# Optimization experiments

Measured on AMD Instinct MI355X. Metric: run time of the kernel, lower is better.

Reference implementation:

```python
"""One layer of a hybrid streaming-encoder trunk (post-LN DeepNorm + adaLN conditioning).

Inputs:  x (BATCH, SEQ, D_MODEL) float32 residual stream, c (BATCH, D_MODEL) float32
         per-sequence conditioning vector, plus per-layer parameters stacked on a
         leading DEPTH axis.
Output:  (BATCH, SEQ, D_MODEL).

Per layer:
  mod = silu(c) W_ada + b_ada -> shift/scale/gate for the mixer and the FFN sub-layer
  u   = LN(x) * (1 + scale1) + shift1
  z   = u W_in  (one combined projection; columns -> FoX q|k|v|forget logits,
                 pooling channels, two branch gates)
  A   = forgetting attention (FoX), per-head data-dependent decay, per-frame causal
  P   = multi-scale trailing mean pooling (windows 2,4,8,16) minus token,
        per-group linear map, per-channel scale
  m   = (sigmoid(gA) * A W_a + sigmoid(gP) * P) W_out
  x   = LN1(alpha * x + gate1 * m)
  u   = LN(x) * (1 + scale2) + shift2
  x   = LN2(alpha * x + gate2 * SwiGLU(u))
"""
import jax, jax.numpy as jnp
from jax import lax

D_MODEL = 4096
BATCH = 1
SEQ = 8192
DEPTH = 1


FOX_HEAD_DIM = 128
FOX_WIDTH = D_MODEL // 2
FOX_HEADS = FOX_WIDTH // FOX_HEAD_DIM
Q_BLOCK = 128

POOL_WINDOWS = (2, 4, 8, 16)
POOL_GROUPS = len(POOL_WINDOWS)
POOL_WIDTH = D_MODEL // 2
POOL_GROUP_DIM = POOL_WIDTH // POOL_GROUPS
POOL_OUT_GROUP = D_MODEL // POOL_GROUPS

N_BRANCHES = 2
IN_COLS = 3 * FOX_WIDTH + FOX_HEADS + POOL_WIDTH + N_BRANCHES * D_MODEL

FFN_HIDDEN = -(-(8 * D_MODEL) // (3 * 256)) * 256

ALPHA = (2 * DEPTH) ** 0.25
BETA = (8 * DEPTH) ** -0.25
LN_EPS = 1e-5


def _layer_norm(x, gain=None, bias=None):
    xf = x.astype(jnp.float32)
    mu = jnp.mean(xf, axis=-1, keepdims=True)
    var = jnp.mean(jnp.square(xf - mu), axis=-1, keepdims=True)
    y = (xf - mu) * lax.rsqrt(var + LN_EPS)
    if gain is not None:
        y = y * gain.astype(jnp.float32) + bias.astype(jnp.float32)
    return y.astype(x.dtype)


def _fox_attention(q, k, v, fcum):
    """Forgetting attention. q,k,v: (B,S,H,Dh); fcum: (B,S,H) float32 inclusive
    cumulative sum of log forget gates. logit[t,s] = q_t.k_s/sqrt(Dh) + fcum[t] - fcum[s],
    s <= t. Swept over 128-query blocks. Returns (B,S,H*Dh)."""
    B, S, H, Dh = q.shape
    nb = S // Q_BLOCK
    scale = Dh ** -0.5
    kh = k.transpose(0, 2, 1, 3)
    vh = v.transpose(0, 2, 1, 3)
    fk = fcum.transpose(0, 2, 1)
    qb = q.reshape(B, nb, Q_BLOCK, H, Dh).transpose(1, 0, 3, 2, 4)
    fq = fk.reshape(B, H, nb, Q_BLOCK).transpose(2, 0, 1, 3)
    k_pos = jnp.arange(S)

    def one_block(args):
        q_blk, fq_blk, blk = args
        q_pos = blk * Q_BLOCK + jnp.arange(Q_BLOCK)
        logits = jnp.einsum('bhqd,bhkd->bhqk', q_blk, kh).astype(jnp.float32) * scale
        logits = logits + (fq_blk[..., :, None] - fk[..., None, :])
        mask = k_pos[None, :] <= q_pos[:, None]
        logits = jnp.where(mask, logits, -jnp.inf)
        probs = jax.nn.softmax(logits, axis=-1)
        return jnp.einsum('bhqk,bhkd->bhqd', probs.astype(vh.dtype), vh)

    out = lax.map(one_block, (qb, fq, jnp.arange(nb)))
    return out.transpose(1, 0, 3, 2, 4).reshape(B, S, H * Dh)


def _multiscale_pool(p, w_pool, pool_scale):
    """p: (B,S,POOL_WIDTH). Group g takes the trailing mean over POOL_WINDOWS[g]
    frames (cumulative-sum form, count excludes padding) minus the token itself,
    then a per-group linear map to POOL_OUT_GROUP and a per-channel scale.
    Returns (B,S,D_MODEL)."""
    B, S, _ = p.shape
    pg = p.reshape(B, S, POOL_GROUPS, POOL_GROUP_DIM).astype(jnp.float32)
    csum = jnp.cumsum(pg, axis=1)
    t = jnp.arange(S)
    outs = []
    for g, w in enumerate(POOL_WINDOWS):
        cg = csum[:, :, g]
        lag = jnp.pad(cg, ((0, 0), (w, 0), (0, 0)))[:, :S]
        cnt = jnp.minimum(t + 1, w).astype(jnp.float32)[None, :, None]
        outs.append((cg - lag) / cnt - pg[:, :, g])
    pooled = jnp.stack(outs, axis=2).astype(p.dtype)
    y = jnp.einsum('bsgc,gce->bsge', pooled, w_pool).reshape(B, S, D_MODEL)
    return y * pool_scale


def _token_mixer(u, w_in, b_forget, w_attn_out, w_pool, pool_scale, w_out):
    B, S, _ = u.shape
    z = u @ w_in
    F, H = FOX_WIDTH, FOX_HEADS
    o1 = 3 * F
    o2 = o1 + H
    o3 = o2 + POOL_WIDTH
    o4 = o3 + D_MODEL
    q = z[..., 0:F].reshape(B, S, H, FOX_HEAD_DIM)
    k = z[..., F:2 * F].reshape(B, S, H, FOX_HEAD_DIM)
    v = z[..., 2 * F:o1].reshape(B, S, H, FOX_HEAD_DIM)
    f_logit = z[..., o1:o2].astype(jnp.float32) + b_forget.astype(jnp.float32)
    p = z[..., o2:o3]
    gate_a = jax.nn.sigmoid(z[..., o3:o4])
    gate_p = jax.nn.sigmoid(z[..., o4:])

    fcum = jnp.cumsum(jax.nn.log_sigmoid(f_logit), axis=1)
    y_a = _fox_attention(q, k, v, fcum) @ w_attn_out
    y_p = _multiscale_pool(p, w_pool, pool_scale)
    return (gate_a * y_a + gate_p * y_p) @ w_out


def _swiglu(u, w_gate_up, w_down):
    h = u @ w_gate_up
    g, up = h[..., :FFN_HIDDEN], h[..., FFN_HIDDEN:]
    return (jax.nn.silu(g) * up) @ w_down


def setup_inputs(seed: int = 0) -> dict:
    key = jax.random.key(seed)
    ks = jax.random.split(key, 17)
    L, D = DEPTH, D_MODEL
    nrm = lambda k, shape: jax.random.normal(k, shape, jnp.float32)
    x = nrm(ks[0], (BATCH, SEQ, D))
    c = nrm(ks[1], (BATCH, D))
    w_ada = nrm(ks[2], (L, D, 6 * D)) * (0.5 * D ** -0.5)
    b_ada = nrm(ks[3], (L, 6 * D)) * 0.02
    col_scale = jnp.ones((IN_COLS,), jnp.float32).at[2 * FOX_WIDTH:3 * FOX_WIDTH].set(BETA)
    w_in = nrm(ks[4], (L, D, IN_COLS)) * (D ** -0.5) * col_scale
    b_forget = (jnp.linspace(1.0, 6.0, FOX_HEADS, dtype=jnp.float32)[None, :]
                + 0.1 * nrm(ks[5], (L, FOX_HEADS)))
    w_attn_out = nrm(ks[6], (L, FOX_WIDTH, D)) * FOX_WIDTH ** -0.5
    w_pool = nrm(ks[7], (L, POOL_GROUPS, POOL_GROUP_DIM, POOL_OUT_GROUP)) * POOL_GROUP_DIM ** -0.5
    pool_scale = 1.0 + 0.1 * nrm(ks[8], (L, D))
    w_out = nrm(ks[9], (L, D, D)) * (D ** -0.5) * BETA
    ln1_g = 1.0 + 0.02 * nrm(ks[10], (L, D))
    ln1_b = 0.02 * nrm(ks[11], (L, D))
    w_gate_up = nrm(ks[12], (L, D, 2 * FFN_HIDDEN)) * D ** -0.5
    w_down = nrm(ks[13], (L, FFN_HIDDEN, D)) * (FFN_HIDDEN ** -0.5) * BETA
    ln2_g = 1.0 + 0.02 * nrm(ks[14], (L, D))
    ln2_b = 0.02 * nrm(ks[15], (L, D))
    return {"x": x, "c": c, "w_ada": w_ada, "b_ada": b_ada, "w_in": w_in,
            "b_forget": b_forget, "w_attn_out": w_attn_out, "w_pool": w_pool,
            "pool_scale": pool_scale, "w_out": w_out, "ln1_g": ln1_g, "ln1_b": ln1_b,
            "w_gate_up": w_gate_up, "w_down": w_down, "ln2_g": ln2_g, "ln2_b": ln2_b}


def reference(x, c, w_ada, b_ada, w_in, b_forget, w_attn_out, w_pool, pool_scale,
              w_out, ln1_g, ln1_b, w_gate_up, w_down, ln2_g, ln2_b):
    D = D_MODEL
    for l in range(DEPTH):
        mod = (jax.nn.silu(c) @ w_ada[l] + b_ada[l])[:, None, :]
        sh1, sc1, g1 = mod[..., 0:D], mod[..., D:2 * D], mod[..., 2 * D:3 * D]
        sh2, sc2, g2 = mod[..., 3 * D:4 * D], mod[..., 4 * D:5 * D], mod[..., 5 * D:]
        u = _layer_norm(x) * (1.0 + sc1) + sh1
        m = _token_mixer(u, w_in[l], b_forget[l], w_attn_out[l], w_pool[l],
                         pool_scale[l], w_out[l])
        x = _layer_norm(ALPHA * x + g1 * m, ln1_g[l], ln1_b[l])
        u = _layer_norm(x) * (1.0 + sc2) + sh2
        f = _swiglu(u, w_gate_up[l], w_down[l])
        x = _layer_norm(ALPHA * x + g2 * f, ln2_g[l], ln2_b[l])
    return x
```

## Files before the change

kernel.hip:

```cpp
#include <hip/hip_runtime.h>
#include <cstdio>
#include <cstdint>

#define GAS __attribute__((address_space(1)))
#define LAS __attribute__((address_space(3)))
typedef unsigned short bf16;
typedef short bf16x8 __attribute__((ext_vector_type(8)));
typedef short s16x4 __attribute__((ext_vector_type(4)));
typedef float f32x4 __attribute__((ext_vector_type(4)));
typedef float f32x16 __attribute__((ext_vector_type(16)));
typedef unsigned u32x4 __attribute__((ext_vector_type(4)));
typedef unsigned u32x2 __attribute__((ext_vector_type(2)));

constexpr int S = 8192, D = 4096, NH = 16, HD = 128, FW = 2048, PW = 2048, FFN = 11008, INC = 16400, D6 = 6 * D;
constexpr int NZ = 16384;
constexpr int NGU = 2 * FFN;
constexpr float LN_EPS = 1e-5f;
constexpr float ALPHA = 1.189207115002721f;
constexpr float ATT_SCALE = 0.08838834764831845f;
constexpr float INV_ATT_SCALE = 11.313708498984761f;
constexpr int NWAVES = 8, NTHREADS = 512;

constexpr size_t MiB = 1u << 20;
constexpr size_t WS_CTL = 0;
constexpr size_t WS_MODP = 1 * MiB;
constexpr size_t WS_MOD = 2 * MiB;
constexpr size_t WS_FL = 3 * MiB;
constexpr size_t WS_BK = 4 * MiB;
constexpr size_t WS_WF = 5 * MiB;
constexpr size_t WS_WZ = 8 * MiB;
constexpr size_t WS_WA = WS_WZ + 128 * MiB;
constexpr size_t WS_WP = WS_WA + 16 * MiB;
constexpr size_t WS_WO = WS_WP + 4 * MiB;
constexpr size_t WS_WGU = WS_WO + 32 * MiB;
constexpr size_t WS_WD = WS_WGU + 172 * MiB;
constexpr size_t WS_U = WS_WD + 86 * MiB;
constexpr size_t WS_QH = WS_U + 64 * MiB;
constexpr size_t WS_KH = WS_QH + 32 * MiB;
constexpr size_t WS_VH = WS_KH + 32 * MiB;
constexpr size_t WS_VT = WS_VH + 32 * MiB;
constexpr size_t WS_PP = WS_VT + 32 * MiB;
constexpr size_t WS_GA = WS_PP + 32 * MiB;
constexpr size_t WS_GP = WS_GA + 64 * MiB;
constexpr size_t WS_ACT = WS_QH;
constexpr size_t WS_PL = WS_GP + 64 * MiB;
constexpr size_t WS_AO = WS_PL + 32 * MiB;
constexpr size_t WS_T = WS_AO + 32 * MiB;
constexpr size_t WS_MX = WS_T + 128 * MiB;
constexpr size_t WS_Y = WS_MX + 64 * MiB;
constexpr size_t WS_X1 = WS_Y + 128 * MiB;
constexpr size_t WS_END = WS_X1 + 128 * MiB;
static_assert(WS_QH + 172 * MiB <= WS_GP && WS_KH == WS_QH + 32 * MiB && WS_VH == WS_KH + 32 * MiB, "ACT overlay / QKV contiguity");

constexpr int LDS_BYTES = 147456;
constexpr int MISC_OFF = 131072 + 320;
constexpr int CW_BAR = 4096;
constexpr size_t CTL_ZERO_BYTES = 1u << 20;

__device__ __forceinline__ unsigned cvt_pk_bf16(float lo, float hi) { unsigned r; asm volatile("v_cvt_pk_bf16_f32 %0, %1, %2" : "=v"(r) : "v"(lo), "v"(hi)); return r; }
__device__ __forceinline__ bf16 f2bf(float f) { return (bf16)(cvt_pk_bf16(f, 0.f) & 0xffffu); }
__device__ __forceinline__ float bf2f(bf16 b) { return __uint_as_float(((unsigned)b) << 16); }
__device__ __forceinline__ float wave_sum(float v) {
#pragma unroll
    for (int o = 1; o < 64; o <<= 1) v += __shfl_xor(v, o);
    return v;
}
__device__ __forceinline__ float sigmoidf_(float x) { return 1.0f / (1.0f + __expf(-x)); }
#define LDS_WAIT() asm volatile("s_waitcnt lgkmcnt(0)" ::: "memory")
#define VM_WAIT() asm volatile("s_waitcnt vmcnt(0)" ::: "memory")

struct Ctx {
    LAS unsigned char* lds;
    int tid, lane, wave, G;
    const float *x, *c, *w_ada, *b_ada, *w_in, *b_forget, *w_attn_out, *w_pool, *pool_scale, *w_out, *ln1_g, *ln1_b, *w_gate_up, *w_down, *ln2_g, *ln2_b;
    float* out;
    unsigned char* ws;
};
#define WSP(T, off) ((T*)(C.ws + (off)))

__device__ __forceinline__ void conv_item(const float* W, int ldw, int k0, int srcn0, bf16* dst, int ldd, int dstr0, const float* rscale, LAS float* scr, int lane) {
#pragma unroll 8
    for (int i = 0; i < 32; ++i) { const int kk = 2 * i + (lane >> 5); scr[kk * 33 + (lane & 31)] = W[(size_t)(k0 + kk) * ldw + srcn0 + (lane & 31)]; }
    LDS_WAIT(); asm volatile("" ::: "memory");
    const int c = lane & 7;
#pragma unroll
    for (int j = 0; j < 4; ++j) { const int n = (lane >> 3) + 8 * j; const LAS float* s = scr + (8 * c) * 33 + n;
        const float sc = rscale ? rscale[dstr0 + n] : 1.0f;
        u32x4 o; o.x = cvt_pk_bf16(s[0 * 33] * sc, s[1 * 33] * sc); o.y = cvt_pk_bf16(s[2 * 33] * sc, s[3 * 33] * sc); o.z = cvt_pk_bf16(s[4 * 33] * sc, s[5 * 33] * sc); o.w = cvt_pk_bf16(s[6 * 33] * sc, s[7 * 33] * sc);
        *(u32x4*)(dst + (size_t)(dstr0 + n) * ldd + k0 + 8 * c) = o; }
    LDS_WAIT(); asm volatile("" ::: "memory");
}

__device__ __forceinline__ void ph_prologue(Ctx& C) {
    {
        LAS float* sl = (LAS float*)C.lds;
        LAS float* red = sl + 512;
        float* modp = WSP(float, WS_MODP);
        for (int task = blockIdx.x; task < 256; task += C.G) {
            const int kg = task >> 5, cs = task & 31;
            { const float cv = C.c[512 * kg + C.tid]; sl[C.tid] = cv / (1.0f + __expf(-cv)); }
            __syncthreads();
            f32x4 acc[3] = {};
            const f32x4* wrow = (const f32x4*)(C.w_ada + (size_t)(512 * kg + 64 * C.wave) * D6) + cs * 192 + C.lane;
#pragma unroll 4
            for (int r = 0; r < 64; ++r) { const float s = sl[64 * C.wave + r];
#pragma unroll
                for (int q = 0; q < 3; ++q) { const f32x4 v = wrow[(size_t)r * (D6 / 4) + 64 * q]; acc[q] += v * s; } }
#pragma unroll
            for (int q = 0; q < 3; ++q) *(LAS f32x4*)(red + C.wave * 768 + (C.lane + 64 * q) * 4) = acc[q];
            __syncthreads();
            if (C.tid < 192) { f32x4 s = {0.f, 0.f, 0.f, 0.f};
#pragma unroll
                for (int w = 0; w < 8; ++w) s += *(LAS f32x4*)(red + w * 768 + C.tid * 4);
                *(f32x4*)(modp + (size_t)kg * D6 + cs * 768 + C.tid * 4) = s; }
            __syncthreads();
        }
    }
    {
        LAS float* scr = (LAS float*)(C.lds + C.wave * 16384);
        const int gw = blockIdx.x * NWAVES + C.wave, NGW = C.G * NWAVES;
        constexpr int I_ZA = 64 * 192, I_ZB = 64 * 320, I_A = 32 * 128, I_P = 4 * 8 * 32, I_O = 64 * 128, I_GU = 64 * 688, I_D = 172 * 128;
        constexpr int NITEMS = I_ZA + I_ZB + I_A + I_P + I_O + I_GU + I_D;
        for (int it = gw; it < NITEMS; it += NGW) {
            int r = it;
            if (r < I_GU) { const int kb = r / 688, nb = r % 688, r0 = 32 * nb, tile = r0 >> 8, within = r0 & 255, half = within >> 7, j0 = tile * 128 + (within & 127);
                conv_item(C.w_gate_up, NGU, 64 * kb, half * FFN + j0, WSP(bf16, WS_WGU), D, r0, nullptr, scr, C.lane); continue; } r -= I_GU;
            if (r < I_D) { const int kb = r / 128, nb = r % 128; conv_item(C.w_down, D, 64 * kb, 32 * nb, WSP(bf16, WS_WD), FFN, 32 * nb, nullptr, scr, C.lane); continue; } r -= I_D;
            if (r < I_O) { const int kb = r / 128, nb = r % 128; conv_item(C.w_out, D, 64 * kb, 32 * nb, WSP(bf16, WS_WO), D, 32 * nb, nullptr, scr, C.lane); continue; } r -= I_O;
            if (r < I_A) { const int kb = r / 128, nb = r % 128; conv_item(C.w_attn_out, D, 64 * kb, 32 * nb, WSP(bf16, WS_WA), FW, 32 * nb, nullptr, scr, C.lane); continue; } r -= I_A;
            if (r < I_P) { const int g = r / 256, rr = r % 256, kb = rr / 32, nb = rr % 32;
                conv_item(C.w_pool + (size_t)g * 512 * 1024, 1024, 64 * kb, 32 * nb, WSP(bf16, WS_WP), 512, 1024 * g + 32 * nb, C.pool_scale, scr, C.lane); continue; } r -= I_P;
            if (r < I_ZA) { const int kb = r / 192, nb = r % 192; conv_item(C.w_in, INC, 64 * kb, 32 * nb, WSP(bf16, WS_WZ), D, 32 * nb, nullptr, scr, C.lane); continue; } r -= I_ZA;
            { const int kb = r / 320, nb = r % 320; conv_item(C.w_in, INC, 64 * kb, 6160 + 32 * nb, WSP(bf16, WS_WZ), D, 6144 + 32 * nb, nullptr, scr, C.lane); }
        }
        bf16* wf = WSP(bf16, WS_WF);
        for (int g = blockIdx.x * NTHREADS + C.tid; g < 16 * D; g += C.G * NTHREADS) { const int h = g & 15, k = g >> 4; wf[h * D + k] = f2bf(C.w_in[(size_t)k * INC + 6144 + h]); }
    }
}

__device__ __forceinline__ void row_load(const float* rowp, int lane, f32x4 (&v)[16]) {
    const f32x4* p = (const f32x4*)rowp + lane;
#pragma unroll
    for (int j = 0; j < 16; ++j) v[j] = p[64 * j];
}
__device__ __forceinline__ void row_normalize(f32x4 (&v)[16]) {
    float s = 0.f;
#pragma unroll
    for (int j = 0; j < 16; ++j) s += (v[j].x + v[j].y) + (v[j].z + v[j].w);
    const float mean = wave_sum(s) * (1.0f / D); float s2 = 0.f;
#pragma unroll
    for (int j = 0; j < 16; ++j) { v[j] = v[j] - mean; s2 += (v[j].x * v[j].x + v[j].y * v[j].y) + (v[j].z * v[j].z + v[j].w * v[j].w); }
    const float rstd = 1.0f / sqrtf(wave_sum(s2) * (1.0f / D) + LN_EPS);
#pragma unroll
    for (int j = 0; j < 16; ++j) v[j] = v[j] * rstd;
}
__device__ __forceinline__ void mod_to_lds(Ctx& C, LAS float* dst, int chunk, float add) {
    const float* modp = WSP(float, WS_MODP);
    for (int c = C.tid; c < D; c += NTHREADS) { float s = C.b_ada[chunk * D + c];
#pragma unroll
        for (int kg = 0; kg < 8; ++kg) s += modp[(size_t)kg * D6 + chunk * D + c];
        dst[c] = s + add; }
}

__device__ __forceinline__ void ph_ln1(Ctx& C) {
    LAS float* sc = (LAS float*)C.lds; LAS float* sh = sc + D;
    mod_to_lds(C, sh, 0, 0.f); mod_to_lds(C, sc, 1, 1.f);
    { const float* modp = WSP(float, WS_MODP); float* mod = WSP(float, WS_MOD);
      for (int j = blockIdx.x * NTHREADS + C.tid; j < D6; j += C.G * NTHREADS) { float s = C.b_ada[j];
#pragma unroll
          for (int kg = 0; kg < 8; ++kg) s += modp[(size_t)kg * D6 + j];
          mod[j] = s; } }
    __syncthreads();
    bf16* U = WSP(bf16, WS_U);
    for (int row = blockIdx.x * NWAVES + C.wave; row < S; row += C.G * NWAVES) {
        f32x4 v[16]; row_load(C.x + (size_t)row * D, C.lane, v); row_normalize(v);
        u32x2* o = (u32x2*)(U + (size_t)row * D) + C.lane;
#pragma unroll
        for (int j = 0; j < 16; ++j) { const f32x4 a = *(LAS f32x4*)(sc + 4 * (C.lane + 64 * j)), b = *(LAS f32x4*)(sh + 4 * (C.lane + 64 * j)); const f32x4 r = v[j] * a + b;
            u32x2 w; w.x = cvt_pk_bf16(r.x, r.y); w.y = cvt_pk_bf16(r.z, r.w); o[64 * j] = w; }
    }
}
__device__ __forceinline__ void ph_ln_mid(Ctx& C) {
    LAS float* g = (LAS float*)C.lds; LAS float* b = g + D; LAS float* sc = b + D; LAS float* sh = sc + D;
    const float* mod = WSP(float, WS_MOD);
    for (int c = C.tid; c < D; c += NTHREADS) { g[c] = C.ln1_g[c]; b[c] = C.ln1_b[c]; sh[c] = mod[3 * D + c]; sc[c] = 1.0f + mod[4 * D + c]; }
    __syncthreads();
    bf16* U = WSP(bf16, WS_U); const float* Y = WSP(float, WS_Y); float* X1 = WSP(float, WS_X1);
    for (int row = blockIdx.x * NWAVES + C.wave; row < S; row += C.G * NWAVES) {
        f32x4 v[16]; row_load(Y + (size_t)row * D, C.lane, v); row_normalize(v);
        f32x4* xo = (f32x4*)(X1 + (size_t)row * D) + C.lane;
#pragma unroll
        for (int j = 0; j < 16; ++j) { const f32x4 a = *(LAS f32x4*)(g + 4 * (C.lane + 64 * j)), bb = *(LAS f32x4*)(b + 4 * (C.lane + 64 * j)); v[j] = v[j] * a + bb; xo[64 * j] = v[j]; }
        row_normalize(v);
        u32x2* o = (u32x2*)(U + (size_t)row * D) + C.lane;
#pragma unroll
        for (int j = 0; j < 16; ++j) { const f32x4 a = *(LAS f32x4*)(sc + 4 * (C.lane + 64 * j)), bb = *(LAS f32x4*)(sh + 4 * (C.lane + 64 * j)); const f32x4 r = v[j] * a + bb;
            u32x2 w; w.x = cvt_pk_bf16(r.x, r.y); w.y = cvt_pk_bf16(r.z, r.w); o[64 * j] = w; }
    }
}
__device__ __forceinline__ void ph_ln_final(Ctx& C) {
    LAS float* g = (LAS float*)C.lds; LAS float* b = g + D;
    for (int c = C.tid; c < D; c += NTHREADS) { g[c] = C.ln2_g[c]; b[c] = C.ln2_b[c]; }
    __syncthreads();
    const float* Y = WSP(float, WS_Y);
    for (int row = blockIdx.x * NWAVES + C.wave; row < S; row += C.G * NWAVES) {
        f32x4 v[16]; row_load(Y + (size_t)row * D, C.lane, v); row_normalize(v);
        f32x4* xo = (f32x4*)(C.out + (size_t)row * D) + C.lane;
#pragma unroll
        for (int j = 0; j < 16; ++j) { const f32x4 a = *(LAS f32x4*)(g + 4 * (C.lane + 64 * j)), bb = *(LAS f32x4*)(b + 4 * (C.lane + 64 * j)); xo[64 * j] = v[j] * a + bb; }
    }
}

__device__ __forceinline__ void ph_flogit(Ctx& C) {
    const bf16* U = WSP(bf16, WS_U); const bf16* WF = WSP(bf16, WS_WF); float* FL = WSP(float, WS_FL);
    LAS float* red = (LAS float*)C.lds;
    const int fr = C.lane & 15, fq = C.lane >> 4, rg = C.wave >> 2, kq = C.wave & 3;
    for (int blk = blockIdx.x; blk < S / 32; blk += C.G) {
        const int row = 32 * blk + 16 * rg + fr;
        const bf16* ap = U + (size_t)row * D + 1024 * kq + 8 * fq; const bf16* bp = WF + (size_t)fr * D + 1024 * kq + 8 * fq;
        f32x4 acc = {0.f, 0.f, 0.f, 0.f};
#pragma unroll 8
        for (int k = 0; k < 32; ++k) { const bf16x8 a = *(const bf16x8*)(ap + 32 * k), b = *(const bf16x8*)(bp + 32 * k); acc = __builtin_amdgcn_mfma_f32_16x16x32_bf16(a, b, acc, 0, 0, 0); }
        *(LAS f32x4*)(red + C.wave * 256 + C.lane * 4) = acc;
        __syncthreads();
        if (kq == 0) { f32x4 s = acc;
#pragma unroll
            for (int w = 1; w < 4; ++w) s += *(LAS f32x4*)(red + (C.wave + w) * 256 + C.lane * 4);
            s += C.b_forget[fr];
            *(f32x4*)(FL + (size_t)fr * S + 32 * blk + 16 * rg + 4 * fq) = s; }
        __syncthreads();
    }
}

__device__ __forceinline__ void ph_scan_pool(Ctx& C) {
    LAS float* wsum = (LAS float*)C.lds;
    for (int h = blockIdx.x; h < NH; h += C.G) {
        const float* fl = WSP(float, WS_FL) + (size_t)h * S; float* bk = WSP(float, WS_BK) + (size_t)h * S;
        float v[16];
#pragma unroll
        for (int q = 0; q < 4; ++q) { const f32x4 t = *(const f32x4*)(fl + 16 * C.tid + 4 * q); v[4 * q] = t.x; v[4 * q + 1] = t.y; v[4 * q + 2] = t.z; v[4 * q + 3] = t.w; }
        float run = 0.f;
#pragma unroll
        for (int i = 0; i < 16; ++i) { const float xx = v[i]; const float ls = -(fmaxf(-xx, 0.f) + log1pf(__expf(-fabsf(xx)))); run += ls; v[i] = run; }
        float incl = run;
#pragma unroll
        for (int o = 1; o < 64; o <<= 1) { const float t = __shfl_up(incl, o); if (C.lane >= o) incl += t; }
        if (C.lane == 63) wsum[C.wave] = incl;
        __syncthreads();
        float off = incl - run;
        for (int w = 0; w < C.wave; ++w) off += wsum[w];
#pragma unroll
        for (int q = 0; q < 4; ++q) { f32x4 t; t.x = -(v[4 * q] + off) * INV_ATT_SCALE; t.y = -(v[4 * q + 1] + off) * INV_ATT_SCALE; t.z = -(v[4 * q + 2] + off) * INV_ATT_SCALE; t.w = -(v[4 * q + 3] + off) * INV_ATT_SCALE;
            *(f32x4*)(bk + 16 * C.tid + 4 * q) = t; }
        __syncthreads();
    }
    const bf16* PP = WSP(bf16, WS_PP); bf16* PL = WSP(bf16, WS_PL);
    for (int gt = blockIdx.x * NTHREADS + C.tid; gt < (S / 16) * (PW / 8); gt += C.G * NTHREADS) {
        const int cc = gt & 255, rc = gt >> 8, g = cc >> 6, w = 2 << g, r0 = 16 * rc;
        const bf16* base = PP + 8 * cc; float sum[8] = {0.f, 0.f, 0.f, 0.f, 0.f, 0.f, 0.f, 0.f};
        for (int j = 1; j < w; ++j) { const int r = r0 - j; if (r >= 0) { const bf16x8 t = *(const bf16x8*)(base + (size_t)r * PW);
#pragma unroll
                for (int e = 0; e < 8; ++e) sum[e] += bf2f((bf16)t[e]); } }
        for (int i = 0; i < 16; ++i) { const int r = r0 + i; const bf16x8 t = *(const bf16x8*)(base + (size_t)r * PW);
            const float inv = 1.0f / (float)((r + 1) < w ? (r + 1) : w); float o[8];
#pragma unroll
            for (int e = 0; e < 8; ++e) { const float pv = bf2f((bf16)t[e]); sum[e] += pv; o[e] = sum[e] * inv - pv; }
            u32x4 ow; ow.x = cvt_pk_bf16(o[0], o[1]); ow.y = cvt_pk_bf16(o[2], o[3]); ow.z = cvt_pk_bf16(o[4], o[5]); ow.w = cvt_pk_bf16(o[6], o[7]);
            *(u32x4*)(PL + (size_t)r * PW + 8 * cc) = ow;
            const int ro = r - w + 1; if (ro >= 0) { const bf16x8 t2 = *(const bf16x8*)(base + (size_t)ro * PW);
#pragma unroll
                for (int e = 0; e < 8; ++e) sum[e] -= bf2f((bf16)t2[e]); } }
    }
}

template <bool PAIR, class Epi>
__device__ __forceinline__ void sgemm_phase(Ctx& C, const bf16* A, int lda, const bf16* Bt, int ldb, int M, int N, int K, int grp_cols, int grp_off, const Epi& E) {
    const int fr = C.lane & 15, fq = C.lane >> 4, wm = C.wave >> 2, wn = C.wave & 3;
    const int nTn = N / 256, nT = (M / 128) * nTn;
    for (int t = blockIdx.x; t < nT; t += C.G) {
        const int tm = t / nTn, tn = t % nTn, row0 = tm * 128 + wm * 64;
        const bf16* Ab = A + (size_t)((tn * 256) / grp_cols) * grp_off;
        int brow[4];
#pragma unroll
        for (int j = 0; j < 4; ++j) brow[j] = PAIR ? (tn * 256 + (j >> 1) * 128 + wn * 32 + (j & 1) * 16 + fr) : (tn * 256 + wn * 64 + 16 * j + fr);
        f32x4 acc[4][4];
#pragma unroll
        for (int i = 0; i < 4; ++i)
#pragma unroll
            for (int j = 0; j < 4; ++j) acc[i][j] = (f32x4){0.f, 0.f, 0.f, 0.f};
        for (int k0 = 0; k0 < K; k0 += 32) {
            bf16x8 a[4], b[4];
#pragma unroll
            for (int i = 0; i < 4; ++i) a[i] = *(const bf16x8*)(Ab + (size_t)(row0 + 16 * i + fr) * lda + k0 + 8 * fq);
#pragma unroll
            for (int j = 0; j < 4; ++j) b[j] = *(const bf16x8*)(Bt + (size_t)brow[j] * ldb + k0 + 8 * fq);
#pragma unroll
            for (int i = 0; i < 4; ++i)
#pragma unroll
                for (int j = 0; j < 4; ++j) acc[i][j] = __builtin_amdgcn_mfma_f32_16x16x32_bf16(a[i], b[j], acc[i][j], 0, 0, 0);
        }
        if constexpr (PAIR) {
#pragma unroll
            for (int i = 0; i < 4; ++i)
#pragma unroll
                for (int j = 0; j < 2; ++j)
#pragma unroll
                    for (int e = 0; e < 4; ++e) E(row0 + 16 * i + 4 * fq + e, tn * 128 + wn * 32 + j * 16 + fr, acc[i][j][e], acc[i][j + 2][e]);
        } else {
#pragma unroll
            for (int i = 0; i < 4; ++i)
#pragma unroll
                for (int j = 0; j < 4; ++j)
#pragma unroll
                    for (int e = 0; e < 4; ++e) E(row0 + 16 * i + 4 * fq + e, tn * 256 + wn * 64 + 16 * j + fr, acc[i][j][e]);
        }
    }
}

__device__ __forceinline__ int crow(int r, int hi) { return (r & 3) + 8 * (r >> 2) + 4 * hi; }
__device__ __forceinline__ void ph_attn_simple(Ctx& C) {
    const bf16* QH = WSP(bf16, WS_QH); const bf16* KH = WSP(bf16, WS_KH); const bf16* VT = WSP(bf16, WS_VT); const float* BK = WSP(float, WS_BK); bf16* AO = WSP(bf16, WS_AO);
    LAS float* wl = (LAS float*)C.lds + C.wave * 64;
    const int c32 = C.lane & 31, hi = C.lane >> 5;
    constexpr float C2 = 1.4426950408889634f * ATT_SCALE;
    const int gw = blockIdx.x * NWAVES + C.wave, NGW = C.G * NWAVES;
    for (int u = gw; u < NH * 256; u += NGW) {
        const int h = u & 15, idx = u >> 4, half = idx >> 7, qb = half ? (idx & 127) : 255 - (idx & 127);
        const int q0 = 32 * qb;
        const bf16* Qp = QH + ((size_t)h * S + q0 + c32) * HD + 8 * hi;
        bf16x8 qf[8];
#pragma unroll
        for (int d0 = 0; d0 < 8; ++d0) qf[d0] = *(const bf16x8*)(Qp + 16 * d0);
        f32x16 o[4];
#pragma unroll
        for (int d = 0; d < 4; ++d)
#pragma unroll
            for (int r = 0; r < 16; ++r) o[d][r] = 0.f;
        float m_run = -1e30f, l_run = 0.f;
        for (int jt = 0; jt <= qb; ++jt) {
            const int k0 = 32 * jt;
            f32x16 p;
#pragma unroll
            for (int r = 0; r < 16; ++r) p[r] = 0.f;
            const bf16* Kp = KH + ((size_t)h * S + k0 + c32) * HD + 8 * hi;
#pragma unroll
            for (int d0 = 0; d0 < 8; ++d0) { const bf16x8 kf = *(const bf16x8*)(Kp + 16 * d0); p = __builtin_amdgcn_mfma_f32_32x32x16_bf16(kf, qf[d0], p, 0, 0, 0); }
            float mx = -__builtin_inff();
#pragma unroll
            for (int r = 0; r < 16; ++r) { const int key = k0 + crow(r, hi); float sv = (p[r] + BK[(size_t)h * S + key]) * C2; if (key > q0 + c32) sv = -__builtin_inff(); p[r] = sv; mx = fmaxf(mx, sv); }
            mx = fmaxf(mx, __shfl_xor(mx, 32));
            const float m_new = fmaxf(m_run, mx), alpha = exp2f(m_run - m_new); m_run = m_new;
            float ps = 0.f;
#pragma unroll
            for (int r = 0; r < 16; ++r) { p[r] = exp2f(p[r] - m_new); ps += p[r]; }
            ps += __shfl_xor(ps, 32);
            l_run = l_run * alpha + ps;
            if (hi == 0) wl[c32] = alpha;
            LDS_WAIT(); asm volatile("" ::: "memory");
#pragma unroll
            for (int r = 0; r < 16; ++r) { const float a = wl[crow(r, hi)];
#pragma unroll
                for (int d = 0; d < 4; ++d) o[d][r] *= a; }
            LDS_WAIT(); asm volatile("" ::: "memory");
            bf16x8 pa[2];
#pragma unroll
            for (int ks = 0; ks < 2; ++ks) { u32x4 w; w.x = cvt_pk_bf16(p[8 * ks + 0], p[8 * ks + 1]); w.y = cvt_pk_bf16(p[8 * ks + 2], p[8 * ks + 3]); w.z = cvt_pk_bf16(p[8 * ks + 4], p[8 * ks + 5]); w.w = cvt_pk_bf16(p[8 * ks + 6], p[8 * ks + 7]); pa[ks] = *reinterpret_cast<bf16x8*>(&w); }
#pragma unroll
            for (int d = 0; d < 4; ++d) { const bf16* vp = VT + ((size_t)h * HD + 32 * d + c32) * S + k0 + 4 * hi;
#pragma unroll
                for (int ks = 0; ks < 2; ++ks) { const s16x4 v0 = *(const s16x4*)(vp + 16 * ks), v1 = *(const s16x4*)(vp + 16 * ks + 8);
                    const bf16x8 vb = {v0[0], v0[1], v0[2], v0[3], v1[0], v1[1], v1[2], v1[3]};
                    o[d] = __builtin_amdgcn_mfma_f32_32x32x16_bf16(pa[ks], vb, o[d], 0, 0, 0); } }
        }
        if (hi == 0) wl[c32] = 1.0f / l_run;
        LDS_WAIT(); asm volatile("" ::: "memory");
#pragma unroll
        for (int r = 0; r < 16; ++r) { const int qr = crow(r, hi); const float il = wl[qr];
#pragma unroll
            for (int d = 0; d < 4; ++d) AO[(size_t)(q0 + qr) * FW + h * HD + 32 * d + c32] = f2bf(o[d][r] * il); }
        LDS_WAIT(); asm volatile("" ::: "memory");
    }
}

struct EZs { bf16 *QH, *VT, *PP, *GA, *GP;
    __device__ __forceinline__ void operator()(int row, int col, float v) const {
        if (col < 6144) { const int part = col >> 11, h = (col & 2047) >> 7, d = col & 127; bf16* dst = QH + (size_t)part * (16u << 20); const bf16 b = f2bf(v);
            dst[((size_t)h * S + row) * HD + d] = b; if (part == 2) VT[((size_t)h * HD + d) * S + row] = b; }
        else if (col < 8192) PP[(size_t)row * PW + (col - 6144)] = f2bf(v);
        else if (col < 12288) GA[(size_t)row * D + (col - 8192)] = f2bf(sigmoidf_(v));
        else GP[(size_t)row * D + (col - 12288)] = f2bf(sigmoidf_(v)); } };
struct ETs { const bf16* GP; float* T;
    __device__ __forceinline__ void operator()(int row, int col, float v) const { T[(size_t)row * D + col] = bf2f(GP[(size_t)row * D + col]) * v; } };
struct EMs { const bf16* GA; const float* T; bf16* MX;
    __device__ __forceinline__ void operator()(int row, int col, float v) const { MX[(size_t)row * D + col] = f2bf(bf2f(GA[(size_t)row * D + col]) * v + T[(size_t)row * D + col]); } };
struct EYs { const float* base; const float* gate; float* Y;
    __device__ __forceinline__ void operator()(int row, int col, float v) const { Y[(size_t)row * D + col] = ALPHA * base[(size_t)row * D + col] + gate[col] * v; } };
struct EGUs { bf16* ACT;
    __device__ __forceinline__ void operator()(int row, int j, float g, float up) const { ACT[(size_t)row * FFN + j] = f2bf(g / (1.0f + __expf(-g)) * up); } };

namespace pg8 {
constexpr int BM = 256, BK = 64, HALF = 128, HTB = HALF * BK * 2, STAGE_BYTES = 8 * HTB, NXCD = 8, WGM = 8;
__host__ __device__ __forceinline__ int lds_byte(int r, int c) { const int st = (r >> 4) * 2 + (c >> 5), rr = r & 15, cc = c & 31, ob = rr * 64 + cc * 2; return st * 1024 + (ob ^ (((ob >> 9) & 1) << 5)); }
__host__ __device__ __forceinline__ void stage_rc(int b, int& R, int& C) { const int st = b / 1024, sb = b % 1024, swz = sb ^ (((sb >> 9) & 1) << 5); R = (st >> 1) * 16 + swz / 64; C = (st & 1) * 32 + (swz % 64) / 2; }
__host__ __device__ __forceinline__ int perm32(int rho) { const int n = rho >> 4, i = rho & 15; return 8 * (i >> 2) + 4 * n + (i & 3); }
struct Unit { int pm, pn; };
struct Gemm { const bf16* A; const bf16* Bt; int M, N, K, lda, grp_tiles, grp_off; };
struct StaticOrder {
    int nM, nN, nwg, G, c;
    __host__ __device__ void init(int M, int N, int G_, int c_) { nM = M / BM; nN = N / BM; nwg = nM * nN; G = G_; c = c_; }
    __host__ __device__ bool next(int i, Unit& u) const {
        const long L = (long)i * G + c; if (L >= nwg) return false;
        int wgid = (int)L; { const int q = nwg / NXCD, r = nwg % NXCD, xcd = wgid % NXCD, off = wgid / NXCD; wgid = (xcd < r ? xcd * (q + 1) : r * (q + 1) + (xcd - r) * q) + off; }
        const int nig = WGM * nN, gid = wgid / nig, fm = gid * WGM, gsz = (nM - fm) < WGM ? (nM - fm) : WGM;
        u.pm = fm + ((wgid % nig) % gsz); u.pn = (wgid % nig) / gsz; return true;
    }
    __device__ __forceinline__ void a_ready(const Unit&) const {}
    __device__ __forceinline__ void done(const Unit&) const {}
};
template <class Epi, class Sched, bool ALIGN_EPI = false, bool SP2 = false>
__device__ __forceinline__ void gemm_phase(LAS unsigned char* lds, const Gemm g, const Sched& S, const Epi& E) {
    const int tid = threadIdx.x, wid = __builtin_amdgcn_readfirstlane(tid >> 6), lane = tid & 63, wr = wid >> 2, wc = wid & 3, fr = lane & 15, fq = lane >> 4;
    const int K = g.K, nt = K / BK, lda = g.lda;
    unsigned voffA[2], voffB[2];
#pragma unroll
    for (int i = 0; i < 2; ++i) { int R, Cc; stage_rc(tid * 16 + i * 8192, R, Cc); const int Rb = Epi::PERM ? ((R & ~31) + perm32(R & 31)) : R;
        voffA[i] = (unsigned)(R * lda + Cc) * 2u; voffB[i] = (unsigned)(Rb * K + Cc) * 2u; }
    const size_t kstep = (size_t)(BK * 2);
    const size_t hstepA = (size_t)HALF * lda * 2, hstepB = (size_t)HALF * K * 2;
    const size_t tstepA = 2 * hstepA, tstepB = 2 * hstepB;
    const unsigned ldsw = (unsigned)wid * 1024u;
    const int aoff = lds_byte(wr * 64 + fr, fq * 8), boff = lds_byte(wc * 32 + fr, fq * 8);
#define PG8_SA(b, h) (((b) * 2 + (h)) * HTB)
#define PG8_SB(b, h) ((4 + (b) * 2 + (h)) * HTB)
#define PG8_STAGE(bufoff, gbase, voff) do { _Pragma("unroll") for (int _i = 0; _i < 2; ++_i) \
        __builtin_amdgcn_global_load_lds((const unsigned*)((const char*)(gbase) + (voff)[_i]), (LAS unsigned*)(lds + (bufoff) + ldsw + _i * 8192), 16, 0, 0); } while (0)
#define PG8_LDA(dst, b, h) do { _Pragma("unroll") for (int m = 0; m < 4; ++m) _Pragma("unroll") for (int k = 0; k < 2; ++k) dst[m][k] = *(const LAS bf16x8*)(lds + PG8_SA(b, h) + aoff + m * 2048 + k * 1024); } while (0)
#define PG8_LDB(dst, b, h) do { _Pragma("unroll") for (int n = 0; n < 2; ++n) _Pragma("unroll") for (int k = 0; k < 2; ++k) dst[n][k] = *(const LAS bf16x8*)(lds + PG8_SB(b, h) + boff + n * 2048 + k * 1024); } while (0)
#define PG8_MMA(ai, bj, At, Bt) do { __builtin_amdgcn_s_setprio(1); _Pragma("unroll") for (int m = 0; m < 4; ++m) _Pragma("unroll") for (int n = 0; n < 2; ++n) _Pragma("unroll") for (int k = 0; k < 2; ++k) \
        acc[ai][bj][m][n] = __builtin_amdgcn_mfma_f32_16x16x32_bf16(Bt[n][k], At[m][k], acc[ai][bj][m][n], 0, 0, 0); __builtin_amdgcn_s_setprio(0); } while (0)
#define PG8_WAIT_V(n) asm volatile("s_waitcnt vmcnt(" #n ")" ::: "memory")
#define PG8_WAIT_L(n) asm volatile("s_waitcnt lgkmcnt(" #n ")" ::: "memory")
#define PG8_BAR __builtin_amdgcn_s_barrier()
#define PG8_SCHED __builtin_amdgcn_sched_barrier(0)
#define PG8_ABASE(u) ((const char*)g.A + (size_t)(u).pm * tstepA + (size_t)((u).pn / g.grp_tiles) * g.grp_off * 2)
    Unit cur, nxt; int ui = 0;
    if (!S.next(0, cur)) return;
    f32x4 acc[2][2][4][2];
#pragma unroll
    for (int a = 0; a < 2; ++a)
#pragma unroll
        for (int b = 0; b < 2; ++b)
#pragma unroll
            for (int m = 0; m < 4; ++m)
#pragma unroll
                for (int n = 0; n < 2; ++n) acc[a][b][m][n] = (f32x4){0.f, 0.f, 0.f, 0.f};
    bf16x8 At[4][2], B0[2][2], B1[2][2];
    const char* cA = PG8_ABASE(cur); const char* cB = (const char*)g.Bt + (size_t)cur.pn * tstepB;
    S.a_ready(cur);
    if constexpr (SP2) {
        PG8_STAGE(PG8_SB(0, 0), cB, voffB); PG8_STAGE(PG8_SB(0, 1), cB + hstepB, voffB); PG8_STAGE(PG8_SA(0, 0), cA, voffA); PG8_STAGE(PG8_SA(0, 1), cA + hstepA, voffA);
        if (wr == 1) PG8_BAR;
        PG8_WAIT_V(2); PG8_BAR;
        PG8_STAGE(PG8_SB(1, 0), cB + kstep, voffB); PG8_STAGE(PG8_SA(1, 0), cA + kstep, voffA); PG8_STAGE(PG8_SB(1, 1), cB + hstepB + kstep, voffB);
        PG8_WAIT_V(6); PG8_BAR;
    } else {
        PG8_STAGE(PG8_SB(0, 0), cB, voffB); PG8_STAGE(PG8_SA(0, 0), cA, voffA); PG8_STAGE(PG8_SB(0, 1), cB + hstepB, voffB); PG8_STAGE(PG8_SA(0, 1), cA + hstepA, voffA);
        if (wr == 1) PG8_BAR;
        PG8_WAIT_V(4); PG8_BAR;
        PG8_STAGE(PG8_SB(1, 0), cB + kstep, voffB); PG8_STAGE(PG8_SA(1, 0), cA + kstep, voffA); PG8_STAGE(PG8_SB(1, 1), cB + hstepB + kstep, voffB);
        PG8_WAIT_V(6); PG8_BAR;
    }
    for (;;) {
        const bool has_next = S.next(ui + 1, nxt);
        const char* nA = has_next ? PG8_ABASE(nxt) : cA; const char* nB = has_next ? (const char*)g.Bt + (size_t)nxt.pn * tstepB : cB;
        for (int t = 0; t < nt; t += 2) {
            const bool last = (t == nt - 2);
            const char* a1 = cA + (size_t)(t + 1) * kstep;
            const char* a2 = last ? nA : cA + (size_t)(t + 2) * kstep; const char* b2 = last ? nB : cB + (size_t)(t + 2) * kstep;
            const char* a3 = a2 + kstep; const char* b3 = b2 + kstep;
            if (last && has_next) S.a_ready(nxt);
            if constexpr (SP2) {
            PG8_LDB(B0, 0, 0); PG8_LDB(B1, 0, 1); PG8_SCHED; PG8_LDA(At, 0, 0); PG8_STAGE(PG8_SA(1, 1), a1 + hstepA, voffA);
            PG8_WAIT_V(8); PG8_WAIT_L(0); PG8_BAR; PG8_MMA(0, 0, At, B0); PG8_MMA(0, 1, At, B1); PG8_BAR; PG8_SCHED;
            PG8_LDA(At, 0, 1); PG8_STAGE(PG8_SB(0, 0), b2, voffB); PG8_STAGE(PG8_SB(0, 1), b2 + hstepB, voffB); PG8_STAGE(PG8_SA(0, 0), a2, voffA);
            PG8_WAIT_V(8); PG8_WAIT_L(0); PG8_BAR; PG8_MMA(1, 0, At, B0); PG8_MMA(1, 1, At, B1); PG8_BAR; PG8_SCHED;
            PG8_LDB(B0, 1, 0); PG8_LDB(B1, 1, 1); PG8_SCHED; PG8_LDA(At, 1, 0); PG8_STAGE(PG8_SA(0, 1), a2 + hstepA, voffA);
            PG8_WAIT_V(8); PG8_WAIT_L(0); PG8_BAR; PG8_MMA(0, 0, At, B0); PG8_MMA(0, 1, At, B1); PG8_BAR; PG8_SCHED;
            PG8_LDA(At, 1, 1); PG8_STAGE(PG8_SB(1, 0), b3, voffB); PG8_STAGE(PG8_SB(1, 1), b3 + hstepB, voffB); PG8_STAGE(PG8_SA(1, 0), a3, voffA);
            PG8_WAIT_V(8); PG8_WAIT_L(0); PG8_BAR; PG8_MMA(1, 0, At, B0); PG8_MMA(1, 1, At, B1); PG8_BAR; PG8_SCHED;
            } else {
            PG8_LDB(B0, 0, 0); PG8_SCHED; PG8_LDA(At, 0, 0); PG8_STAGE(PG8_SA(1, 1), a1 + hstepA, voffA);
            PG8_WAIT_L(8); PG8_BAR; PG8_WAIT_L(0); PG8_MMA(0, 0, At, B0); PG8_BAR; PG8_SCHED;
            PG8_LDB(B1, 0, 1); PG8_STAGE(PG8_SB(0, 0), b2, voffB);
            PG8_BAR; PG8_WAIT_L(0); PG8_MMA(0, 1, At, B1); PG8_BAR;
            PG8_LDA(At, 0, 1); PG8_STAGE(PG8_SA(0, 0), a2, voffA);
            PG8_BAR; PG8_WAIT_L(0); PG8_MMA(1, 0, At, B0); PG8_BAR; PG8_SCHED;
            PG8_STAGE(PG8_SB(0, 1), b2 + hstepB, voffB);
            PG8_WAIT_V(6); PG8_BAR; PG8_MMA(1, 1, At, B1); PG8_BAR;
            PG8_LDB(B0, 1, 0); PG8_SCHED; PG8_LDA(At, 1, 0); PG8_STAGE(PG8_SA(0, 1), a2 + hstepA, voffA);
            PG8_WAIT_L(8); PG8_BAR; PG8_WAIT_L(0); PG8_MMA(0, 0, At, B0); PG8_BAR; PG8_SCHED;
            PG8_LDB(B1, 1, 1); PG8_STAGE(PG8_SB(1, 0), b3, voffB);
            PG8_BAR; PG8_WAIT_L(0); PG8_MMA(0, 1, At, B1); PG8_BAR;
            PG8_LDA(At, 1, 1); PG8_STAGE(PG8_SA(1, 0), a3, voffA);
            PG8_BAR; PG8_WAIT_L(0); PG8_MMA(1, 0, At, B0); PG8_BAR; PG8_SCHED;
            PG8_STAGE(PG8_SB(1, 1), b3 + hstepB, voffB);
            PG8_WAIT_V(6); PG8_BAR; PG8_MMA(1, 1, At, B1); PG8_BAR;
            }
        }
        if constexpr (ALIGN_EPI) { if (wr == 0) PG8_BAR; }
        E(acc, cur, wr, wc, fr, fq); S.done(cur);
        if (!has_next) break;
#pragma unroll
        for (int a = 0; a < 2; ++a)
#pragma unroll
            for (int b = 0; b < 2; ++b)
#pragma unroll
                for (int m = 0; m < 4; ++m)
#pragma unroll
                    for (int n = 0; n < 2; ++n) acc[a][b][m][n] = (f32x4){0.f, 0.f, 0.f, 0.f};
        cur = nxt; cA = nA; cB = nB; ++ui;
        if constexpr (ALIGN_EPI) { if (wr == 1) PG8_BAR; }
    }
    PG8_WAIT_V(0);
    if constexpr (!ALIGN_EPI) { if (wr == 0) PG8_BAR; }
    PG8_BAR;
#undef PG8_SA
#undef PG8_SB
#undef PG8_STAGE
#undef PG8_LDA
#undef PG8_LDB
#undef PG8_MMA
#undef PG8_WAIT_V
#undef PG8_WAIT_L
#undef PG8_BAR
#undef PG8_SCHED
#undef PG8_ABASE
}
__device__ __forceinline__ u32x4 pack8(const f32x4 v0, const f32x4 v1) { u32x4 w; w.x = cvt_pk_bf16(v0[0], v0[1]); w.y = cvt_pk_bf16(v0[2], v0[3]); w.z = cvt_pk_bf16(v1[0], v1[1]); w.w = cvt_pk_bf16(v1[2], v1[3]); return w; }
__device__ __forceinline__ f32x4 sig4(const f32x4 v) { f32x4 r; r.x = __builtin_amdgcn_rcpf(1.0f + __builtin_amdgcn_exp2f(-1.4426950408889634f * v.x)); r.y = __builtin_amdgcn_rcpf(1.0f + __builtin_amdgcn_exp2f(-1.4426950408889634f * v.y));
    r.z = __builtin_amdgcn_rcpf(1.0f + __builtin_amdgcn_exp2f(-1.4426950408889634f * v.z)); r.w = __builtin_amdgcn_rcpf(1.0f + __builtin_amdgcn_exp2f(-1.4426950408889634f * v.w)); return r; }
__device__ __forceinline__ void bf8_to_f32(const u32x4 w, f32x4& lo, f32x4& hi) { lo.x = __uint_as_float(w.x << 16); lo.y = __uint_as_float(w.x & 0xffff0000u); lo.z = __uint_as_float(w.y << 16); lo.w = __uint_as_float(w.y & 0xffff0000u);
    hi.x = __uint_as_float(w.z << 16); hi.y = __uint_as_float(w.z & 0xffff0000u); hi.z = __uint_as_float(w.w << 16); hi.w = __uint_as_float(w.w & 0xffff0000u); }
struct EpiZ { static constexpr bool PERM = true;
    unsigned char* ws; bf16* VT;
    __device__ __forceinline__ void operator()(const f32x4 (&acc)[2][2][4][2], const Unit& u, int wr, int wc, int fr, int fq) const {
        const int row0 = u.pm * BM + wr * 64 + fr, cw = wc * 32 + 8 * fq; bf16* QH = (bf16*)(ws + WS_QH);
        if (u.pn < 24) {
            const int part = u.pn >> 3, h0 = (u.pn & 7) * 2;
#pragma unroll
            for (int ai = 0; ai < 2; ++ai)
#pragma unroll
                for (int m = 0; m < 4; ++m) { const int row = row0 + ai * HALF + m * 16;
#pragma unroll
                    for (int bj = 0; bj < 2; ++bj) { const u32x4 w = pack8(acc[ai][bj][m][0], acc[ai][bj][m][1]);
                        *(u32x4*)(QH + (size_t)part * (16u << 20) + ((size_t)(h0 + bj) * S + row) * HD + cw) = w;
                        if (VT != nullptr && part == 2) { const unsigned ww[4] = {w.x, w.y, w.z, w.w};
#pragma unroll
                            for (int e = 0; e < 8; ++e) VT[((size_t)(h0 + bj) * HD + cw + e) * S + row] = (bf16)((ww[e >> 1] >> (16 * (e & 1))) & 0xffffu); } } }
        } else {
            const bool sg = u.pn >= 32; const int ld = u.pn < 32 ? PW : D, ct = u.pn < 32 ? u.pn - 24 : (u.pn < 48 ? u.pn - 32 : u.pn - 48);
            bf16* dst = (bf16*)(ws + (u.pn < 32 ? WS_PP : (u.pn < 48 ? WS_GA : WS_GP)));
#pragma unroll
            for (int ai = 0; ai < 2; ++ai)
#pragma unroll
                for (int m = 0; m < 4; ++m) { bf16* rowp = dst + (size_t)(row0 + ai * HALF + m * 16) * ld + ct * BM + cw;
#pragma unroll
                    for (int bj = 0; bj < 2; ++bj) { f32x4 v0 = acc[ai][bj][m][0], v1 = acc[ai][bj][m][1]; if (sg) { v0 = sig4(v0); v1 = sig4(v1); }
                        *(u32x4*)(rowp + bj * HALF) = pack8(v0, v1); } }
        }
    }
};
struct EpiT { static constexpr bool PERM = false;
    const bf16* GP; float* T;
    __device__ __forceinline__ void operator()(const f32x4 (&acc)[2][2][4][2], const Unit& u, int wr, int wc, int fr, int fq) const {
        const int row0 = u.pm * BM + wr * 64 + fr, col0 = u.pn * BM + wc * 32 + 4 * fq;
#pragma unroll
        for (int ai = 0; ai < 2; ++ai)
#pragma unroll
            for (int m = 0; m < 4; ++m) { const size_t off = (size_t)(row0 + ai * HALF + m * 16) * D + col0;
#pragma unroll
                for (int bj = 0; bj < 2; ++bj)
#pragma unroll
                    for (int n = 0; n < 2; ++n) { const u32x2 gw = *(const u32x2*)(GP + off + bj * HALF + n * 16); f32x4 gv; gv.x = __uint_as_float(gw.x << 16); gv.y = __uint_as_float(gw.x & 0xffff0000u); gv.z = __uint_as_float(gw.y << 16); gv.w = __uint_as_float(gw.y & 0xffff0000u);
                        *(f32x4*)(T + off + bj * HALF + n * 16) = acc[ai][bj][m][n] * gv; } }
    }
};
struct EpiM { static constexpr bool PERM = true;
    const bf16* GA; const float* T; bf16* MX;
    __device__ __forceinline__ void operator()(const f32x4 (&acc)[2][2][4][2], const Unit& u, int wr, int wc, int fr, int fq) const {
        const int row0 = u.pm * BM + wr * 64 + fr, col0 = u.pn * BM + wc * 32 + 8 * fq;
#pragma unroll
        for (int ai = 0; ai < 2; ++ai)
#pragma unroll
            for (int m = 0; m < 4; ++m) { const size_t off = (size_t)(row0 + ai * HALF + m * 16) * D + col0;
#pragma unroll
                for (int bj = 0; bj < 2; ++bj) { f32x4 g0, g1; bf8_to_f32(*(const u32x4*)(GA + off + bj * HALF), g0, g1);
                    const f32x4 t0 = *(const f32x4*)(T + off + bj * HALF), t1 = *(const f32x4*)(T + off + bj * HALF + 4);
                    *(u32x4*)(MX + off + bj * HALF) = pack8(acc[ai][bj][m][0] * g0 + t0, acc[ai][bj][m][1] * g1 + t1); } }
    }
};
struct EpiY { static constexpr bool PERM = false;
    const float* base; const float* gate; float* Y;
    __device__ __forceinline__ void operator()(const f32x4 (&acc)[2][2][4][2], const Unit& u, int wr, int wc, int fr, int fq) const {
        const int row0 = u.pm * BM + wr * 64 + fr, col0 = u.pn * BM + wc * 32 + 4 * fq;
        f32x4 gv[2][2];
#pragma unroll
        for (int bj = 0; bj < 2; ++bj)
#pragma unroll
            for (int n = 0; n < 2; ++n) gv[bj][n] = *(const f32x4*)(gate + col0 + bj * HALF + n * 16);
#pragma unroll
        for (int ai = 0; ai < 2; ++ai)
#pragma unroll
            for (int m = 0; m < 4; ++m) { const size_t off = (size_t)(row0 + ai * HALF + m * 16) * D + col0;
#pragma unroll
                for (int bj = 0; bj < 2; ++bj)
#pragma unroll
                    for (int n = 0; n < 2; ++n) { const f32x4 bs = *(const f32x4*)(base + off + bj * HALF + n * 16);
                        *(f32x4*)(Y + off + bj * HALF + n * 16) = bs * ALPHA + acc[ai][bj][m][n] * gv[bj][n]; } }
    }
};
struct EpiGU { static constexpr bool PERM = true;
    bf16* ACT;
    __device__ __forceinline__ void operator()(const f32x4 (&acc)[2][2][4][2], const Unit& u, int wr, int wc, int fr, int fq) const {
        const int row0 = u.pm * BM + wr * 64 + fr, j0 = u.pn * HALF + wc * 32 + 8 * fq;
#pragma unroll
        for (int ai = 0; ai < 2; ++ai)
#pragma unroll
            for (int m = 0; m < 4; ++m) { const f32x4 a0 = acc[ai][0][m][0] * sig4(acc[ai][0][m][0]) * acc[ai][1][m][0], a1 = acc[ai][0][m][1] * sig4(acc[ai][0][m][1]) * acc[ai][1][m][1];
                *(u32x4*)(ACT + (size_t)(row0 + ai * HALF + m * 16) * FFN + j0) = pack8(a0, a1); }
    }
};
}

namespace att {
constexpr int NW = 8, QBLK = 32, KVBLK = 64, QB = NW * QBLK;
constexpr int SHM_V = KVBLK * HD * 2, SHM_K = KVBLK * HD * 2;
constexpr int OFF_WS = 3 * SHM_V + 2 * SHM_K, OFF_B = OFF_WS + NW * 64 * 4, LDS_ATT = OFF_B + 2 * 256;
static_assert(LDS_ATT <= 131072, "attention LDS");
constexpr float THR = 8.f;
#define KSWZ(row, colB) ((row) * 256 + ((colB) ^ (((row) & 7) << 4)))
#define SBAR() __builtin_amdgcn_sched_barrier(0)
__device__ __forceinline__ int v_st(int k, int c) { const int kk = (k & ~0xC) | ((k & 4) << 1) | ((k & 8) >> 1); return ((kk >> 3) * 4 + (c >> 5)) * 512 + ((kk & 7) * 32 + (c & 31)) * 2; }
__device__ __forceinline__ int v_rd_base(int lane) { return ((lane & 3) << 3) | (((lane >> 2) & 3) << 6) | (((lane >> 4) & 1) << 5) | (((lane >> 5) & 1) << 8); }
constexpr int v_rd_off(int d0, int ks, int half) { return d0 * 512 + ks * 4096 + half * 2048; }
__device__ __forceinline__ bf16x8 pack8v(f32x4 a, f32x4 b) { u32x4 w = {cvt_pk_bf16(a[0], a[1]), cvt_pk_bf16(a[2], a[3]), cvt_pk_bf16(b[0], b[1]), cvt_pk_bf16(b[2], b[3])}; return *reinterpret_cast<bf16x8*>(&w); }
__device__ __forceinline__ void mask_tile(f32x16& p0, f32x16& p1, int dq) {
    const float NEG = -__builtin_inff();
#pragma unroll
    for (int r = 0; r < 16; ++r) { const int c = (r & 3) + 8 * (r >> 2); if (dq - c < 0) p0[r] = NEG; if (dq - c - 32 < 0) p1[r] = NEG; }
}
__device__ __forceinline__ void add_bias(f32x16& p0, f32x16& p1, LAS const char* bl_) {
    LAS const float* bl = (LAS const float*)bl_;
#pragma unroll
    for (int i = 0; i < 4; ++i) { const f32x4 a = *(LAS const f32x4*)(bl + 8 * i), b = *(LAS const f32x4*)(bl + 32 + 8 * i);
        p0[4 * i] += a[0]; p0[4 * i + 1] += a[1]; p0[4 * i + 2] += a[2]; p0[4 * i + 3] += a[3]; p1[4 * i] += b[0]; p1[4 * i + 1] += b[1]; p1[4 * i + 2] += b[2]; p1[4 * i + 3] += b[3]; }
}
__device__ __forceinline__ void partialSM(f32x16& p0, f32x16& p1, float& m_reg, float& mn, float& alpha) {
    float pmax = p0[0];
#pragma unroll
    for (int r = 1; r < 16; ++r) pmax = fmaxf(pmax, p0[r]);
#pragma unroll
    for (int r = 0; r < 16; ++r) pmax = fmaxf(pmax, p1[r]);
    { auto rr = __builtin_amdgcn_permlane32_swap(__float_as_uint(pmax), __float_as_uint(pmax), false, false); pmax = fmaxf(__uint_as_float(rr[0]), __uint_as_float(rr[1])); }
    constexpr float C2 = 1.4426950408889634f * ATT_SCALE;
    if (__builtin_expect(__all((pmax - m_reg) * ATT_SCALE <= THR), 1)) { mn = m_reg; alpha = 1.f; }
    else { mn = fmaxf(m_reg, pmax); alpha = __builtin_amdgcn_exp2f((m_reg - mn) * C2); m_reg = mn; }
    const float mnL = -mn * C2;
#pragma unroll
    for (int r = 0; r < 16; ++r) p0[r] = fmaf(p0[r], C2, mnL);
#pragma unroll
    for (int r = 0; r < 16; ++r) p1[r] = fmaf(p1[r], C2, mnL);
#pragma unroll
    for (int r = 0; r < 16; ++r) p0[r] = __builtin_amdgcn_exp2f(p0[r]);
}
__device__ __forceinline__ void finishSM(f32x16& p0, f32x16& p1, float alpha, float& l_reg, bf16x8& pa0, bf16x8& pa1, bf16x8& pa2, bf16x8& pa3) {
#pragma unroll
    for (int r = 0; r < 16; ++r) p1[r] = __builtin_amdgcn_exp2f(p1[r]);
    float ps = 0;
#pragma unroll
    for (int r = 0; r < 16; ++r) ps += p0[r];
#pragma unroll
    for (int r = 0; r < 16; ++r) ps += p1[r];
    { auto rr = __builtin_amdgcn_permlane32_swap(__float_as_uint(ps), __float_as_uint(ps), false, false); ps = __uint_as_float(rr[0]) + __uint_as_float(rr[1]); }
    l_reg = l_reg * alpha + ps;
#define PK4(P, B_, OUT) do { unsigned a0 = cvt_pk_bf16(P[B_+0], P[B_+1]), a1 = cvt_pk_bf16(P[B_+2], P[B_+3]);                          \
        unsigned b0 = cvt_pk_bf16(P[B_+4], P[B_+5]), b1 = cvt_pk_bf16(P[B_+6], P[B_+7]);                                             \
        auto r0 = __builtin_amdgcn_permlane32_swap(a0, b0, false, false); auto r1 = __builtin_amdgcn_permlane32_swap(a1, b1, false, false); \
        u32x4 w = {r0[0], r1[0], r0[1], r1[1]}; OUT = *reinterpret_cast<bf16x8*>(&w); } while (0)
    PK4(p0, 0, pa0); PK4(p0, 8, pa1); PK4(p1, 0, pa2); PK4(p1, 8, pa3);
#undef PK4
}
template <int KB>
__device__ __forceinline__ void qkt(f32x16& p0, f32x16& p1, LAS const char* K_lds, int r32, int hi, const bf16x8* qr) {
#pragma unroll
    for (int r = 0; r < 16; ++r) { p0[r] = 0.f; p1[r] = 0.f; }
    LAS const char* kb[4];
#pragma unroll
    for (int dd = 0; dd < 4; ++dd) kb[dd] = K_lds + KB * SHM_K + KSWZ(r32, (dd * 16 + hi * 8) * 2);
#pragma unroll
    for (int d0 = 0; d0 < 8; ++d0) { LAS const char* a = kb[d0 & 3] + (d0 >> 2) * 128;
        bf16x8 b0 = *reinterpret_cast<LAS const bf16x8*>(a);
        bf16x8 b1 = *reinterpret_cast<LAS const bf16x8*>(a + 32 * 256);
        p0 = __builtin_amdgcn_mfma_f32_32x32x16_bf16(b0, qr[d0], p0, 0, 0, 0);
        p1 = __builtin_amdgcn_mfma_f32_32x32x16_bf16(b1, qr[d0], p1, 0, 0, 0); }
}
template <int VB>
__device__ __forceinline__ void pv_tile(f32x16* o, int vb0, bf16x8 pa0, bf16x8 pa1, bf16x8 pa2, bf16x8 pa3) {
#define TRRD(dst, off) asm volatile("ds_read_b64_tr_b16 %0, %1 offset:%2" : "=&v"(dst) : "v"(vb0), "i"(off) : "memory")
#define PV_D0(d0) do { s16x4 l0, l1, l2, l3, h0, h1, h2, h3; constexpr int b_ = VB * SHM_V + v_rd_off(d0, 0, 0);    \
        TRRD(l0, b_); TRRD(h0, b_ + 2048); TRRD(l1, b_ + 4096); TRRD(h1, b_ + 6144); TRRD(l2, b_ + 8192); TRRD(h2, b_ + 10240); TRRD(l3, b_ + 12288); TRRD(h3, b_ + 14336); \
        asm volatile("s_waitcnt lgkmcnt(0)" ::: "memory"); SBAR();   \
        o[d0] = __builtin_amdgcn_mfma_f32_32x32x16_bf16(pa0, (bf16x8){l0[0], l0[1], l0[2], l0[3], h0[0], h0[1], h0[2], h0[3]}, o[d0], 0, 0, 0);   \
        o[d0] = __builtin_amdgcn_mfma_f32_32x32x16_bf16(pa1, (bf16x8){l1[0], l1[1], l1[2], l1[3], h1[0], h1[1], h1[2], h1[3]}, o[d0], 0, 0, 0);   \
        o[d0] = __builtin_amdgcn_mfma_f32_32x32x16_bf16(pa2, (bf16x8){l2[0], l2[1], l2[2], l2[3], h2[0], h2[1], h2[2], h2[3]}, o[d0], 0, 0, 0);   \
        o[d0] = __builtin_amdgcn_mfma_f32_32x32x16_bf16(pa3, (bf16x8){l3[0], l3[1], l3[2], l3[3], h3[0], h3[1], h3[2], h3[3]}, o[d0], 0, 0, 0); } while (0)
    PV_D0(0); PV_D0(1); PV_D0(2); PV_D0(3);
#undef PV_D0
#undef TRRD
}
struct BlockRef { const bf16* Q; const bf16* K; const bf16* V; const float* B; bf16* O; int P0; };
#define VMW() asm volatile("s_waitcnt vmcnt(0)" ::: "memory")
__device__ __forceinline__ void block(const BlockRef& cur, LAS char* lds) {
    const int tid = threadIdx.x, wid = __builtin_amdgcn_readfirstlane(tid >> 6), lane = tid & 63, r32 = lane & 31, hi = lane >> 5;
    const int NT = (cur.P0 + QB - 1) / KVBLK + 1;
    const int qlo = cur.P0 + wid * QBLK, qm = qlo + r32 - 4 * hi;
    LAS char* V_lds = lds; LAS char* K_lds = lds + 3 * SHM_V; LAS char* B_lds = lds + OFF_B;
    LAS float* wsl = (LAS float*)(lds + OFF_WS) + wid * 64; LAS float* li_l = wsl; LAS float* al_l = wsl + 32;
    int kofs, vofs;
    { const int q = wid * 64 + lane;
        { const int row = q >> 4, cp = q & 15, c = cp ^ (row & 7); kofs = row * HD + c * 8; }
        { const int st = q >> 5, kkl = (q >> 2) & 7, cq = q & 3, kk = (st >> 2) * 8 + kkl, c = (st & 3) * 32 + cq * 8, k = (kk & ~0xC) | ((kk & 4) << 1) | ((kk & 8) >> 1); vofs = k * HD + c; } }
    const bf16* Kh = cur.K; const bf16* Vh = cur.V; const float* Bh = cur.B;
#define DMA_TILE(t_, kb_, vs_) do { const int k0_ = (t_) * KVBLK;                                                                                               \
        if (wid == 0) __builtin_amdgcn_global_load_lds((const unsigned*)(Bh + k0_ + lane), (LAS unsigned*)(B_lds + (kb_) * 256), 4, 0, 0);                 \
        _Pragma("unroll") for (int j_ = 0; j_ < 2; ++j_) __builtin_amdgcn_global_load_lds((const unsigned*)(Kh + (size_t)(k0_ + 32 * j_) * HD + kofs), (LAS unsigned*)(K_lds + (kb_) * SHM_K + (j_ * 8 + wid) * 1024), 16, 0, 0); \
        _Pragma("unroll") for (int j_ = 0; j_ < 2; ++j_) __builtin_amdgcn_global_load_lds((const unsigned*)(Vh + (size_t)(k0_ + 32 * j_) * HD + vofs), (LAS unsigned*)(V_lds + (vs_) * SHM_V + (j_ * 8 + wid) * 1024), 16, 0, 0); } while (0)
    DMA_TILE(0, 0, 0);
    bf16x8 qr[8];
#pragma unroll
    for (int d0 = 0; d0 < 8; ++d0) qr[d0] = *(const bf16x8*)(cur.Q + (size_t)(wid * QBLK + r32) * HD + d0 * 16 + hi * 8);
    float m_reg = -1e30f, l_reg = 0; f32x16 o[4];
#pragma unroll
    for (int d = 0; d < 4; ++d)
#pragma unroll
        for (int r = 0; r < 16; ++r) o[d][r] = 0.f;
    const int vb0 = (int)(unsigned)(uintptr_t)V_lds + v_rd_base(lane);
#define RESC(a) do { if (__any((a) < 1.f)) { if (hi == 0) al_l[r32] = (a); asm volatile("s_waitcnt lgkmcnt(0)" ::: "memory");              \
                     _Pragma("unroll") for (int d_ = 0; d_ < 4; ++d_) _Pragma("unroll") for (int r = 0; r < 16; ++r) o[d_][r] *= al_l[crow(r, hi)]; } } while (0)
#define KBASE(t) ((t) * KVBLK)
#define MASKT(P0_, P1_, t, kb_) do { const int kbs_ = KBASE(t); add_bias(P0_, P1_, B_lds + (kb_) * 256 + 16 * hi); if (kbs_ + KVBLK - 1 > qlo) mask_tile(P0_, P1_, qm - kbs_); } while (0)
    f32x16 pA0, pA1, pB0, pB1; float mnA, mnB, alA, alB; bf16x8 pa0, pa1, pa2, pa3;
    VMW(); __syncthreads();
    if (NT > 1) DMA_TILE(1, 1, 1);
    SBAR(); qkt<0>(pA0, pA1, K_lds, r32, hi, qr);
    MASKT(pA0, pA1, 0, 0); partialSM(pA0, pA1, m_reg, mnA, alA);
    VMW(); __syncthreads();
    int vs = 0;
#define HALF_STEP(PX0, PX1, mnX, alX, PY0, PY1, alY, t, KB) do {                                                      \
        SBAR(); qkt<KB>(PX0, PX1, K_lds, r32, hi, qr);                                             \
        finishSM(PY0, PY1, alY, l_reg, pa0, pa1, pa2, pa3); SBAR();                                                           \
        if ((t) + 1 < NT) { DMA_TILE((t) + 1, (KB) ^ 1, (vs == 0 ? 2 : vs - 1)); SBAR(); }                                               \
        pv_tile<0>(o, vb0 + vs * SHM_V, pa0, pa1, pa2, pa3); MASKT(PX0, PX1, (t), KB); partialSM(PX0, PX1, m_reg, mnX, alX);                                        \
        RESC(alX); VMW(); __syncthreads(); vs = (vs == 2 ? 0 : vs + 1); } while (0)
    for (int t = 1; t + 1 < NT; t += 2) {
        HALF_STEP(pB0, pB1, mnB, alB, pA0, pA1, alA, t, 1);
        HALF_STEP(pA0, pA1, mnA, alA, pB0, pB1, alB, t + 1, 0);
    }
    const bool even = (NT & 1) == 0;
    if (even) { SBAR(); qkt<1>(pB0, pB1, K_lds, r32, hi, qr); SBAR(); }
    finishSM(pA0, pA1, alA, l_reg, pa0, pa1, pa2, pa3); SBAR();
    pv_tile<0>(o, vb0 + vs * SHM_V, pa0, pa1, pa2, pa3);
    if (even) { vs = (vs == 2 ? 0 : vs + 1); MASKT(pB0, pB1, NT - 1, 1); partialSM(pB0, pB1, m_reg, mnB, alB); RESC(alB);
        finishSM(pB0, pB1, alB, l_reg, pa0, pa1, pa2, pa3); SBAR(); pv_tile<0>(o, vb0 + vs * SHM_V, pa0, pa1, pa2, pa3); }
    SBAR();
    if (hi == 0) li_l[r32] = l_reg; asm volatile("s_waitcnt lgkmcnt(0)" ::: "memory");
    float rli[16];
#pragma unroll
    for (int r = 0; r < 16; ++r) rli[r] = __builtin_amdgcn_rcpf(li_l[crow(r, hi)]);
    bf16* Ow = cur.O + (size_t)(wid * QBLK) * FW + r32; asm volatile("" : "+v"(Ow));
#pragma unroll
    for (int r = 0; r < 16; ++r) { const int orow = crow(r, hi);
#pragma unroll
        for (int d0 = 0; d0 < 4; ++d0) { const float v = o[d0][r] * rli[r]; const float vn = __shfl_xor(v, 1);
            if ((r32 & 1) == 0) *(GAS unsigned*)(Ow + (size_t)orow * FW + d0 * 32) = cvt_pk_bf16(v, vn); } }
    __syncthreads();
#undef RESC
#undef KBASE
#undef MASKT
#undef HALF_STEP
#undef DMA_TILE
}
#undef VMW
__device__ __forceinline__ BlockRef make_ref(unsigned char* ws, int L, int pass) {
    const int xcd = L & 7, k = L >> 3, h = 2 * xcd + (k >> 4), x = k & 15, qb = pass ? 31 - x : x;
    BlockRef r; r.Q = (const bf16*)(ws + WS_QH) + ((size_t)h * S + (size_t)qb * QB) * HD; r.K = (const bf16*)(ws + WS_KH) + (size_t)h * S * HD; r.V = (const bf16*)(ws + WS_VH) + (size_t)h * S * HD;
    r.B = (const float*)(ws + WS_BK) + (size_t)h * S; r.O = (bf16*)(ws + WS_AO) + (size_t)qb * QB * FW + h * HD; r.P0 = qb * QB; return r;
}
__device__ __forceinline__ void attn_phase(unsigned char* ws, LAS char* lds, int G) {
    for (int L = blockIdx.x; L < 256; L += G)
        for (int pass = 0; pass < 2; ++pass) { const BlockRef cur = make_ref(ws, L, pass); block(cur, lds); }
}
#undef KSWZ
#undef SBAR
}

typedef GAS unsigned gu32;
#define RLX_AGENT __ATOMIC_RELAXED, __HIP_MEMORY_SCOPE_AGENT
#define XB_TMO      128
#define XB_XCNT(j)  (256  + 64 * (j))
#define XB_XSUB(j)  (1280 + 64 * (j))
#define XB_XGEN(j)  (2304 + 64 * (j))
#define XB_TOP      3328
#define XB_TOPGEN   3392
#define XCD_BAR_WORDS 3456
#define XB_SPIN_CAP (1u << 18)

__device__ __forceinline__ unsigned xb_ld(unsigned* p)              { return __hip_atomic_load(p, __ATOMIC_RELAXED, __HIP_MEMORY_SCOPE_AGENT); }
__device__ __forceinline__ unsigned xb_add(unsigned* p, unsigned v) { return __hip_atomic_fetch_add(p, v, __ATOMIC_RELAXED, __HIP_MEMORY_SCOPE_AGENT); }
__device__ __forceinline__ unsigned xb_xcc_id() { return (unsigned)__builtin_amdgcn_s_getreg((3 << 11) | 20) & 0xFu; }
#define XB_SPIN(cond, bar) do { unsigned _sp = 0; while (cond) { __builtin_amdgcn_s_sleep(1); \
    if ((++_sp & 255u) == 0u) { if (xb_ld(&(bar)[XB_TMO])) break; if (_sp > XB_SPIN_CAP) { atomicAdd(&(bar)[XB_TMO], 1u); break; } } } } while (0)

struct XcdBarrier {
    unsigned* bar; unsigned x;
    volatile LAS unsigned* st;
};

__device__ __forceinline__ XcdBarrier xcd_barrier_post(unsigned* bar, volatile LAS unsigned* st) {
    XcdBarrier b; b.bar = bar; b.x = xb_xcc_id(); b.st = st;
    if (threadIdx.x == 0) (void)xb_add(&bar[XB_XCNT(b.x)], 1u);
    return b;
}
__device__ __forceinline__ void xcd_barrier_complete(unsigned* bar, unsigned x, unsigned& nloc, unsigned& nx) {
    const unsigned G = gridDim.x * gridDim.y * gridDim.z;
    unsigned sum, cnt, mine, sp = 0u;
    for (;;) {
        sum = 0u; cnt = 0u; mine = 0u;
#pragma unroll
        for (unsigned j = 0; j < 16; ++j) { const unsigned c = xb_ld(&bar[XB_XCNT(j)]); sum += c; cnt += (c > 0u) ? 1u : 0u; mine = (j == x) ? c : mine; }
        if (sum == G) break;
        __builtin_amdgcn_s_sleep(1);
        if ((++sp & 255u) == 0u) { if (xb_ld(&bar[XB_TMO])) break; if (sp > XB_SPIN_CAP) { atomicAdd(&bar[XB_TMO], 1u); break; } }
    }
    nloc = mine > 0u ? mine : 1u; nx = cnt > 0u ? cnt : 1u;
}

__device__ __forceinline__ void xcd_barrier(const XcdBarrier& b) {
    asm volatile("s_waitcnt vmcnt(0)" ::: "memory");
    __syncthreads();
    if (threadIdx.x == 0) {
        unsigned* bar = b.bar;
        __builtin_amdgcn_s_waitcnt(0);
        unsigned nloc = b.st[0], nx = b.st[1];
        if (nloc == 0u) { xcd_barrier_complete(bar, b.x, nloc, nx); b.st[0] = nloc; b.st[1] = nx; }
        const unsigned old = xb_add(&bar[XB_XSUB(b.x)], 1u);
        const unsigned gen = old / nloc;
        if (old + 1u == (gen + 1u) * nloc) {
            __builtin_amdgcn_fence(__ATOMIC_RELEASE, "agent");
            asm volatile("s_waitcnt vmcnt(0)" ::: "memory");
            const unsigned og = xb_add(&bar[XB_TOP], 1u);
            const unsigned tg = og / nx;
            if (og + 1u == (tg + 1u) * nx) xb_add(&bar[XB_TOPGEN], 1u);
            else XB_SPIN(xb_ld(&bar[XB_TOPGEN]) == tg, bar);
            __builtin_amdgcn_fence(__ATOMIC_ACQUIRE, "agent");
            xb_add(&bar[XB_XGEN(b.x)], 1u);
            asm volatile("s_waitcnt vmcnt(0)" ::: "memory");
        } else {
            XB_SPIN(xb_ld(&bar[XB_XGEN(b.x)]) == gen, bar);
            __builtin_amdgcn_fence(__ATOMIC_ACQUIRE, "agent");
            asm volatile("s_waitcnt vmcnt(0)" ::: "memory");
        }
    }
    __syncthreads();
}


struct Args { const float* in[16]; float* out; unsigned char* ws; int ph_lo, ph_hi; };
constexpr int N_PHASES = 12;
#ifndef FAST_MASK_V
#define FAST_MASK_V 63
#endif
constexpr int FAST_MASK = FAST_MASK_V;
#ifndef SIMPLE_ATTN_V
#define SIMPLE_ATTN_V false
#endif
constexpr bool SIMPLE_ATTN = SIMPLE_ATTN_V;

__global__ void __launch_bounds__(NTHREADS, 2) fwd_kernel(Args args) {
    extern __shared__ __attribute__((aligned(16))) unsigned char lds[];
    Ctx C;
    C.lds = (LAS unsigned char*)lds; C.tid = threadIdx.x; C.lane = C.tid & 63; C.wave = __builtin_amdgcn_readfirstlane(C.tid >> 6); C.G = gridDim.x;
    C.x = args.in[0]; C.c = args.in[1]; C.w_ada = args.in[2]; C.b_ada = args.in[3]; C.w_in = args.in[4]; C.b_forget = args.in[5]; C.w_attn_out = args.in[6]; C.w_pool = args.in[7];
    C.pool_scale = args.in[8]; C.w_out = args.in[9]; C.ln1_g = args.in[10]; C.ln1_b = args.in[11]; C.w_gate_up = args.in[12]; C.w_down = args.in[13]; C.ln2_g = args.in[14]; C.ln2_b = args.in[15];
    C.out = args.out; C.ws = args.ws;
    const int lo = args.ph_lo, hi = args.ph_hi;
    volatile LAS unsigned* MISC = (volatile LAS unsigned*)(C.lds + MISC_OFF);
    for (int u = C.tid; u < 32; u += NTHREADS) MISC[u] = 0u;
    __syncthreads();
    XcdBarrier bar = xcd_barrier_post((unsigned*)(C.ws + WS_CTL) + CW_BAR, MISC + 8);
#define IN(k) (lo <= (k) && (k) < hi)
#define SEAM(k) do { if (IN(k) && IN((k) + 1)) xcd_barrier(bar); } while (0)
    if (IN(0)) ph_prologue(C);
    SEAM(0);
    if (IN(1)) ph_ln1(C);
    SEAM(1);
    if (IN(2)) { ph_flogit(C); __syncthreads();
        if constexpr (FAST_MASK & 1) { pg8::Gemm g{WSP(bf16, WS_U), WSP(bf16, WS_WZ), S, NZ, D, D, 1 << 20, 0}; pg8::StaticOrder So; So.init(S, NZ, C.G, (int)blockIdx.x);
            pg8::EpiZ E{C.ws, SIMPLE_ATTN ? WSP(bf16, WS_VT) : (bf16*)nullptr};
            pg8::gemm_phase<pg8::EpiZ, pg8::StaticOrder, true, true>(C.lds, g, So, E); }
        else { EZs E{WSP(bf16, WS_QH), WSP(bf16, WS_VT), WSP(bf16, WS_PP), WSP(bf16, WS_GA), WSP(bf16, WS_GP)};
            sgemm_phase<false>(C, WSP(bf16, WS_U), D, WSP(bf16, WS_WZ), D, S, NZ, D, 1 << 30, 0, E); } }
    SEAM(2);
    if (IN(3)) ph_scan_pool(C);
    SEAM(3);
    if (IN(4)) { if constexpr (SIMPLE_ATTN) ph_attn_simple(C); else att::attn_phase(C.ws, (LAS char*)C.lds, C.G); }
    SEAM(4);
    if (IN(5)) {
        if constexpr (FAST_MASK & 2) { pg8::Gemm g{WSP(bf16, WS_PL), WSP(bf16, WS_WP), S, D, 512, PW, 4, 512}; pg8::StaticOrder So; So.init(S, D, C.G, (int)blockIdx.x);
            pg8::EpiT E{WSP(bf16, WS_GP), WSP(float, WS_T)}; pg8::gemm_phase<pg8::EpiT, pg8::StaticOrder, true, true>(C.lds, g, So, E); }
        else { ETs E{WSP(bf16, WS_GP), WSP(float, WS_T)}; sgemm_phase<false>(C, WSP(bf16, WS_PL), PW, WSP(bf16, WS_WP), 512, S, D, 512, 1024, 512, E); } }
    SEAM(5);
    if (IN(6)) {
        if constexpr (FAST_MASK & 4) { pg8::Gemm g{WSP(bf16, WS_AO), WSP(bf16, WS_WA), S, D, FW, FW, 1 << 20, 0}; pg8::StaticOrder So; So.init(S, D, C.G, (int)blockIdx.x);
            pg8::EpiM E{WSP(bf16, WS_GA), WSP(float, WS_T), WSP(bf16, WS_MX)}; pg8::gemm_phase<pg8::EpiM, pg8::StaticOrder, true, true>(C.lds, g, So, E); }
        else { EMs E{WSP(bf16, WS_GA), WSP(float, WS_T), WSP(bf16, WS_MX)}; sgemm_phase<false>(C, WSP(bf16, WS_AO), FW, WSP(bf16, WS_WA), FW, S, D, FW, 1 << 30, 0, E); } }
    SEAM(6);
    if (IN(7)) {
        if constexpr (FAST_MASK & 8) { pg8::Gemm g{WSP(bf16, WS_MX), WSP(bf16, WS_WO), S, D, D, D, 1 << 20, 0}; pg8::StaticOrder So; So.init(S, D, C.G, (int)blockIdx.x);
            pg8::EpiY E{C.x, WSP(float, WS_MOD) + 2 * D, WSP(float, WS_Y)}; pg8::gemm_phase<pg8::EpiY, pg8::StaticOrder, true, true>(C.lds, g, So, E); }
        else { EYs E{C.x, WSP(float, WS_MOD) + 2 * D, WSP(float, WS_Y)}; sgemm_phase<false>(C, WSP(bf16, WS_MX), D, WSP(bf16, WS_WO), D, S, D, D, 1 << 30, 0, E); } }
    SEAM(7);
    if (IN(8)) ph_ln_mid(C);
    SEAM(8);
    if (IN(9)) {
        if constexpr (FAST_MASK & 16) { pg8::Gemm g{WSP(bf16, WS_U), WSP(bf16, WS_WGU), S, NGU, D, D, 1 << 20, 0}; pg8::StaticOrder So; So.init(S, NGU, C.G, (int)blockIdx.x);
            pg8::EpiGU E{WSP(bf16, WS_ACT)}; pg8::gemm_phase<pg8::EpiGU, pg8::StaticOrder, true, true>(C.lds, g, So, E); }
        else { EGUs E{WSP(bf16, WS_ACT)}; sgemm_phase<true>(C, WSP(bf16, WS_U), D, WSP(bf16, WS_WGU), D, S, NGU, D, 1 << 30, 0, E); } }
    SEAM(9);
    if (IN(10)) {
        if constexpr (FAST_MASK & 32) { pg8::Gemm g{WSP(bf16, WS_ACT), WSP(bf16, WS_WD), S, D, FFN, FFN, 1 << 20, 0}; pg8::StaticOrder So; So.init(S, D, C.G, (int)blockIdx.x);
            pg8::EpiY E{WSP(float, WS_X1), WSP(float, WS_MOD) + 5 * D, WSP(float, WS_Y)}; pg8::gemm_phase<pg8::EpiY, pg8::StaticOrder, true, true>(C.lds, g, So, E); }
        else { EYs E{WSP(float, WS_X1), WSP(float, WS_MOD) + 5 * D, WSP(float, WS_Y)}; sgemm_phase<false>(C, WSP(bf16, WS_ACT), FFN, WSP(bf16, WS_WD), FFN, S, D, FFN, 1 << 30, 0, E); } }
    SEAM(10);
    if (IN(11)) ph_ln_final(C);
#undef SEAM
#undef IN
}

extern "C" void kernel_launch(void* const* d_in, const int* in_sizes, int n_in, void* d_out, int out_size, void* d_ws, size_t ws_size, hipStream_t stream) {
    static int grid = 0;
    if (grid == 0) {
        if (n_in != 16 || in_sizes[0] != S * D || out_size != S * D || ws_size < WS_END) { fprintf(stderr, "kernel_launch: unexpected shapes (n_in %d, in0 %d, out %d, ws %zu < %zu)\n", n_in, n_in > 0 ? in_sizes[0] : -1, out_size, ws_size, (size_t)WS_END); grid = -1; return; }
        int dev = 0, cus = 0;
        if (hipGetDevice(&dev) != hipSuccess || hipDeviceGetAttribute(&cus, hipDeviceAttributeMultiprocessorCount, dev) != hipSuccess || cus <= 0) cus = 256;
        if (hipFuncSetAttribute((const void*)fwd_kernel, hipFuncAttributeMaxDynamicSharedMemorySize, LDS_BYTES) != hipSuccess) { fprintf(stderr, "kernel_launch: hipFuncSetAttribute failed\n"); grid = -1; return; }
        grid = cus;
    }
    if (grid < 0) return;
    Args a{};
    for (int i = 0; i < 16; ++i) a.in[i] = (const float*)d_in[i];
    a.out = (float*)d_out; a.ws = (unsigned char*)d_ws;
    if (hipMemsetAsync((char*)d_ws + WS_CTL, 0, CTL_ZERO_BYTES, stream) != hipSuccess) { fprintf(stderr, "kernel_launch: memset failed\n"); return; }
    a.ph_lo = 0; a.ph_hi = N_PHASES;
    hipLaunchKernelGGL(fwd_kernel, dim3(grid), dim3(NTHREADS), LDS_BYTES, stream, a);
}
```

Baseline: 3.789 ms.

## Skip negligible attention tiles, split long KV ranges, overlap weight conversion in queue

```diff
diff --git a/kernel.hip b/kernel.hip
--- a/kernel.hip
+++ b/kernel.hip
@@ -20,6 +20,9 @@
 constexpr float ATT_SCALE = 0.08838834764831845f;
 constexpr float INV_ATT_SCALE = 11.313708498984761f;
 constexpr int NWAVES = 8, NTHREADS = 512;
+constexpr bool LATE_CONV_IN_QUEUE = true;
+constexpr int ATT_TMAX = 48;
+constexpr bool SKIP_TILES = true;
 
 constexpr size_t MiB = 1u << 20;
 constexpr size_t WS_CTL = 0;
@@ -52,6 +55,13 @@
 constexpr size_t WS_END = WS_X1 + 128 * MiB;
 static_assert(WS_QH + 172 * MiB <= WS_GP && WS_KH == WS_QH + 32 * MiB && WS_VH == WS_KH + 32 * MiB, "ACT overlay / QKV contiguity");
 
+constexpr size_t WS_JLO = WS_MOD + 512 * 1024;
+constexpr size_t WS_LIST = WS_JLO + 4096;
+constexpr size_t WS_PART = WS_Y;
+constexpr size_t PART_BYTES = 131072 + 2048;
+static_assert(WS_X1 == WS_Y + 128 * MiB && (size_t)1152 * PART_BYTES <= 256 * MiB, "partials overlay");
+constexpr int CW_NORM = 8192;
+constexpr int CW_QCNT = 8448;
 constexpr int LDS_BYTES = 147456;
 constexpr int MISC_OFF = 131072 + 320;
 constexpr int CW_BAR = 4096;
@@ -66,6 +76,7 @@
     return v;
 }
 __device__ __forceinline__ float sigmoidf_(float x) { return 1.0f / (1.0f + __expf(-x)); }
+__device__ __forceinline__ int opaque_tid() { int t = threadIdx.x; asm volatile("" : "+v"(t)); return t; }
 #define LDS_WAIT() asm volatile("s_waitcnt lgkmcnt(0)" ::: "memory")
 #define VM_WAIT() asm volatile("s_waitcnt vmcnt(0)" ::: "memory")
 
@@ -78,17 +89,41 @@
 };
 #define WSP(T, off) ((T*)(C.ws + (off)))
 
-__device__ __forceinline__ void conv_item(const float* W, int ldw, int k0, int srcn0, bf16* dst, int ldd, int dstr0, const float* rscale, LAS float* scr, int lane) {
-#pragma unroll 8
-    for (int i = 0; i < 32; ++i) { const int kk = 2 * i + (lane >> 5); scr[kk * 33 + (lane & 31)] = W[(size_t)(k0 + kk) * ldw + srcn0 + (lane & 31)]; }
+constexpr int CONV_SCR = 64 * 144;
+__device__ __forceinline__ void conv_item64(const float* W, int ldw, int k0, int srcn0, bf16* dst, int ldd, int dstr0, const float* rscale, LAS char* scr, int lane) {
+    const int rr = lane >> 4, c4 = lane & 15;
+    const float* src = W + (size_t)(k0 + 16 * rr) * ldw + srcn0 + 4 * c4;
+    f32x4 v[16];
+#pragma unroll
+    for (int i = 0; i < 16; ++i) v[i] = *(const f32x4*)(src + (size_t)i * ldw);
+    f32x4 sc = {1.f, 1.f, 1.f, 1.f}; if (rscale) sc = *(const f32x4*)(rscale + dstr0 + 4 * c4);
+#pragma unroll
+    for (int e = 0; e < 4; ++e)
+#pragma unroll
+        for (int h = 0; h < 2; ++h) { u32x4 w; w.x = cvt_pk_bf16(v[8 * h + 0][e] * sc[e], v[8 * h + 1][e] * sc[e]); w.y = cvt_pk_bf16(v[8 * h + 2][e] * sc[e], v[8 * h + 3][e] * sc[e]);
+            w.z = cvt_pk_bf16(v[8 * h + 4][e] * sc[e], v[8 * h + 5][e] * sc[e]); w.w = cvt_pk_bf16(v[8 * h + 6][e] * sc[e], v[8 * h + 7][e] * sc[e]);
+            *(LAS u32x4*)(scr + (16 * e + c4) * 144 + (16 * rr + 8 * h) * 2) = w; }
     LDS_WAIT(); asm volatile("" ::: "memory");
-    const int c = lane & 7;
-#pragma unroll
-    for (int j = 0; j < 4; ++j) { const int n = (lane >> 3) + 8 * j; const LAS float* s = scr + (8 * c) * 33 + n;
-        const float sc = rscale ? rscale[dstr0 + n] : 1.0f;
-        u32x4 o; o.x = cvt_pk_bf16(s[0 * 33] * sc, s[1 * 33] * sc); o.y = cvt_pk_bf16(s[2 * 33] * sc, s[3 * 33] * sc); o.z = cvt_pk_bf16(s[4 * 33] * sc, s[5 * 33] * sc); o.w = cvt_pk_bf16(s[6 * 33] * sc, s[7 * 33] * sc);
-        *(u32x4*)(dst + (size_t)(dstr0 + n) * ldd + k0 + 8 * c) = o; }
+#pragma unroll
+    for (int ip = 0; ip < 8; ++ip) { const int n = (lane >> 3) + 8 * ip; const u32x4 w = *(LAS u32x4*)(scr + (16 * (n & 3) + (n >> 2)) * 144 + (lane & 7) * 16);
+        *(u32x4*)(dst + (size_t)(dstr0 + n) * ldd + k0 + 8 * (lane & 7)) = w; }
     LDS_WAIT(); asm volatile("" ::: "memory");
+}
+constexpr int CI_Z = 64 * 256, CI_P = 4 * 8 * 16, CI_A = 32 * 64, CI_O = 64 * 64, CI_GU = 64 * 344, CI_D = 172 * 64;
+constexpr int CI_LATE = CI_P + CI_A + CI_O + CI_GU + CI_D;
+__device__ __forceinline__ void conv_z_item(Ctx& C, int r, LAS char* scr, int lane) {
+    const int kb = r >> 8, nb = r & 255;
+    if (nb < 96) conv_item64(C.w_in, INC, 64 * kb, 64 * nb, WSP(bf16, WS_WZ), D, 64 * nb, nullptr, scr, lane);
+    else conv_item64(C.w_in, INC, 64 * kb, 6160 + 64 * (nb - 96), WSP(bf16, WS_WZ), D, 6144 + 64 * (nb - 96), nullptr, scr, lane);
+}
+__device__ __forceinline__ void conv_late_item(Ctx& C, int r, LAS char* scr, int lane) {
+    if (r < CI_P) { const int g = r >> 7, rem = r & 127, kb = rem >> 4, nb = rem & 15;
+        conv_item64(C.w_pool + (size_t)g * 512 * 1024, 1024, 64 * kb, 64 * nb, WSP(bf16, WS_WP), 512, 1024 * g + 64 * nb, C.pool_scale, scr, lane); return; } r -= CI_P;
+    if (r < CI_A) { const int kb = r >> 6, nb = r & 63; conv_item64(C.w_attn_out, D, 64 * kb, 64 * nb, WSP(bf16, WS_WA), FW, 64 * nb, nullptr, scr, lane); return; } r -= CI_A;
+    if (r < CI_O) { const int kb = r >> 6, nb = r & 63; conv_item64(C.w_out, D, 64 * kb, 64 * nb, WSP(bf16, WS_WO), D, 64 * nb, nullptr, scr, lane); return; } r -= CI_O;
+    if (r < CI_GU) { const int kb = r / 344, nb = r % 344, r0 = 64 * nb, tile = r0 >> 8, within = r0 & 255, half = within >> 7, j0 = tile * 128 + (within & 127);
+        conv_item64(C.w_gate_up, NGU, 64 * kb, half * FFN + j0, WSP(bf16, WS_WGU), D, r0, nullptr, scr, lane); return; } r -= CI_GU;
+    { const int kb = r >> 6, nb = r & 63; conv_item64(C.w_down, D, 64 * kb, 64 * nb, WSP(bf16, WS_WD), FFN, 64 * nb, nullptr, scr, lane); }
 }
 
 __device__ __forceinline__ void ph_prologue(Ctx& C) {
@@ -117,22 +152,10 @@
         }
     }
     {
-        LAS float* scr = (LAS float*)(C.lds + C.wave * 16384);
+        LAS char* scr = (LAS char*)(C.lds + C.wave * CONV_SCR);
         const int gw = blockIdx.x * NWAVES + C.wave, NGW = C.G * NWAVES;
-        constexpr int I_ZA = 64 * 192, I_ZB = 64 * 320, I_A = 32 * 128, I_P = 4 * 8 * 32, I_O = 64 * 128, I_GU = 64 * 688, I_D = 172 * 128;
-        constexpr int NITEMS = I_ZA + I_ZB + I_A + I_P + I_O + I_GU + I_D;
-        for (int it = gw; it < NITEMS; it += NGW) {
-            int r = it;
-            if (r < I_GU) { const int kb = r / 688, nb = r % 688, r0 = 32 * nb, tile = r0 >> 8, within = r0 & 255, half = within >> 7, j0 = tile * 128 + (within & 127);
-                conv_item(C.w_gate_up, NGU, 64 * kb, half * FFN + j0, WSP(bf16, WS_WGU), D, r0, nullptr, scr, C.lane); continue; } r -= I_GU;
-            if (r < I_D) { const int kb = r / 128, nb = r % 128; conv_item(C.w_down, D, 64 * kb, 32 * nb, WSP(bf16, WS_WD), FFN, 32 * nb, nullptr, scr, C.lane); continue; } r -= I_D;
-            if (r < I_O) { const int kb = r / 128, nb = r % 128; conv_item(C.w_out, D, 64 * kb, 32 * nb, WSP(bf16, WS_WO), D, 32 * nb, nullptr, scr, C.lane); continue; } r -= I_O;
-            if (r < I_A) { const int kb = r / 128, nb = r % 128; conv_item(C.w_attn_out, D, 64 * kb, 32 * nb, WSP(bf16, WS_WA), FW, 32 * nb, nullptr, scr, C.lane); continue; } r -= I_A;
-            if (r < I_P) { const int g = r / 256, rr = r % 256, kb = rr / 32, nb = rr % 32;
-                conv_item(C.w_pool + (size_t)g * 512 * 1024, 1024, 64 * kb, 32 * nb, WSP(bf16, WS_WP), 512, 1024 * g + 32 * nb, C.pool_scale, scr, C.lane); continue; } r -= I_P;
-            if (r < I_ZA) { const int kb = r / 192, nb = r % 192; conv_item(C.w_in, INC, 64 * kb, 32 * nb, WSP(bf16, WS_WZ), D, 32 * nb, nullptr, scr, C.lane); continue; } r -= I_ZA;
-            { const int kb = r / 320, nb = r % 320; conv_item(C.w_in, INC, 64 * kb, 6160 + 32 * nb, WSP(bf16, WS_WZ), D, 6144 + 32 * nb, nullptr, scr, C.lane); }
-        }
+        for (int it = gw; it < CI_Z; it += NGW) conv_z_item(C, it, scr, C.lane);
+        if (!LATE_CONV_IN_QUEUE) for (int it = gw; it < CI_LATE; it += NGW) conv_late_item(C, it, scr, C.lane);
         bf16* wf = WSP(bf16, WS_WF);
         for (int g = blockIdx.x * NTHREADS + C.tid; g < 16 * D; g += C.G * NTHREADS) { const int h = g & 15, k = g >> 4; wf[h * D + k] = f2bf(C.w_in[(size_t)k * INC + 6144 + h]); }
     }
@@ -234,6 +257,7 @@
 
 __device__ __forceinline__ void ph_scan_pool(Ctx& C) {
     LAS float* wsum = (LAS float*)C.lds;
+    LAS float* bke = wsum + 16; LAS float* bks = bke + 128; LAS int* jls = (LAS int*)(bks + 32);
     for (int h = blockIdx.x; h < NH; h += C.G) {
         const float* fl = WSP(float, WS_FL) + (size_t)h * S; float* bk = WSP(float, WS_BK) + (size_t)h * S;
         float v[16];
@@ -251,7 +275,22 @@
         for (int w = 0; w < C.wave; ++w) off += wsum[w];
 #pragma unroll
         for (int q = 0; q < 4; ++q) { f32x4 t; t.x = -(v[4 * q] + off) * INV_ATT_SCALE; t.y = -(v[4 * q + 1] + off) * INV_ATT_SCALE; t.z = -(v[4 * q + 2] + off) * INV_ATT_SCALE; t.w = -(v[4 * q + 3] + off) * INV_ATT_SCALE;
-            *(f32x4*)(bk + 16 * C.tid + 4 * q) = t; }
+            *(f32x4*)(bk + 16 * C.tid + 4 * q) = t;
+            if (q == 3 && (C.tid & 3) == 3) bke[C.tid >> 2] = t.w;
+            if (q == 0 && (C.tid & 15) == 0) bks[C.tid >> 4] = t.x; }
+        __syncthreads();
+        if (C.tid < 32) { const int qb = C.tid; const unsigned* nrm = (const unsigned*)(C.ws + WS_CTL) + CW_NORM;
+            float nq = 0.f, nk = 0.f;
+#pragma unroll
+            for (int w = 0; w < 4; ++w) { nq += __uint_as_float(__hip_atomic_load(nrm + (0 * 16 + h) * 4 + w, __ATOMIC_RELAXED, __HIP_MEMORY_SCOPE_AGENT)); nk += __uint_as_float(__hip_atomic_load(nrm + (1 * 16 + h) * 4 + w, __ATOMIC_RELAXED, __HIP_MEMORY_SCOPE_AGENT)); }
+            const float Mh = 104.0f + 2.0f * 1.02f * ATT_SCALE * sqrtf(nq) * sqrtf(nk);
+            int j = 0; while (j < 4 * qb && ATT_SCALE * (bke[j] - bks[qb]) < -Mh) ++j;
+            const int jl = SKIP_TILES ? j : 0; ((int*)(C.ws + WS_JLO))[h * 32 + qb] = jl; jls[qb] = jl; }
+        __syncthreads();
+        if (C.tid == 0) { int* list = (int*)(C.ws + WS_LIST) + h * 96; int cnt = 0;
+            for (int qb = 31; qb >= 0; --qb) { const int jlo = jls[qb], jhi = 4 * (qb + 1), n = jhi - jlo, P = (n + ATT_TMAX - 1) / ATT_TMAX, len = (n + P - 1) / P;
+                for (int p = 0; p < P; ++p) { const int j0 = jlo + p * len, j1 = (j0 + len < jhi) ? j0 + len : jhi; list[1 + cnt++] = j0 | ((j1 - j0) << 8) | (qb << 16) | (p << 24) | ((P > 1 ? 1 : 0) << 28); } }
+            list[0] = cnt; }
         __syncthreads();
     }
     const bf16* PP = WSP(bf16, WS_PP); bf16* PL = WSP(bf16, WS_PL);
@@ -419,7 +458,7 @@
 };
 template <class Epi, class Sched, bool ALIGN_EPI = false, bool SP2 = false>
 __device__ __forceinline__ void gemm_phase(LAS unsigned char* lds, const Gemm g, const Sched& S, const Epi& E) {
-    const int tid = threadIdx.x, wid = __builtin_amdgcn_readfirstlane(tid >> 6), lane = tid & 63, wr = wid >> 2, wc = wid & 3, fr = lane & 15, fq = lane >> 4;
+    const int tid = opaque_tid(), wid = __builtin_amdgcn_readfirstlane(tid >> 6), lane = tid & 63, wr = wid >> 2, wc = wid & 3, fr = lane & 15, fq = lane >> 4;
     const int K = g.K, nt = K / BK, lda = g.lda;
     unsigned voffA[2], voffB[2];
 #pragma unroll
@@ -542,11 +581,24 @@
 __device__ __forceinline__ void bf8_to_f32(const u32x4 w, f32x4& lo, f32x4& hi) { lo.x = __uint_as_float(w.x << 16); lo.y = __uint_as_float(w.x & 0xffff0000u); lo.z = __uint_as_float(w.y << 16); lo.w = __uint_as_float(w.y & 0xffff0000u);
     hi.x = __uint_as_float(w.z << 16); hi.y = __uint_as_float(w.z & 0xffff0000u); hi.z = __uint_as_float(w.w << 16); hi.w = __uint_as_float(w.w & 0xffff0000u); }
 struct EpiZ { static constexpr bool PERM = true;
-    unsigned char* ws; bf16* VT;
+    unsigned char* ws; bf16* VT; unsigned* norm;
     __device__ __forceinline__ void operator()(const f32x4 (&acc)[2][2][4][2], const Unit& u, int wr, int wc, int fr, int fq) const {
         const int row0 = u.pm * BM + wr * 64 + fr, cw = wc * 32 + 8 * fq; bf16* QH = (bf16*)(ws + WS_QH);
         if (u.pn < 24) {
             const int part = u.pn >> 3, h0 = (u.pn & 7) * 2;
+            if (part < 2) {
+#pragma unroll
+                for (int bj = 0; bj < 2; ++bj) { float wmax = 0.f;
+#pragma unroll
+                    for (int ai = 0; ai < 2; ++ai)
+#pragma unroll
+                        for (int m = 0; m < 4; ++m) { const f32x4 a = acc[ai][bj][m][0], b = acc[ai][bj][m][1];
+                            float ss = (a.x * a.x + a.y * a.y) + (a.z * a.z + a.w * a.w) + (b.x * b.x + b.y * b.y) + (b.z * b.z + b.w * b.w);
+                            ss += __shfl_xor(ss, 16); ss += __shfl_xor(ss, 32); wmax = fmaxf(wmax, ss); }
+#pragma unroll
+                    for (int o = 1; o < 16; o <<= 1) wmax = fmaxf(wmax, __shfl_xor(wmax, o));
+                    if (fr == 0 && fq == 0) atomicMax(norm + (part * 16 + h0 + bj) * 4 + wc, __float_as_uint(wmax)); }
+            }
 #pragma unroll
             for (int ai = 0; ai < 2; ++ai)
 #pragma unroll
@@ -720,9 +772,8 @@
 }
 struct BlockRef { const bf16* Q; const bf16* K; const bf16* V; const float* B; bf16* O; int P0; };
 #define VMW() asm volatile("s_waitcnt vmcnt(0)" ::: "memory")
-__device__ __forceinline__ void block(const BlockRef& cur, LAS char* lds) {
-    const int tid = threadIdx.x, wid = __builtin_amdgcn_readfirstlane(tid >> 6), lane = tid & 63, r32 = lane & 31, hi = lane >> 5;
-    const int NT = (cur.P0 + QB - 1) / KVBLK + 1;
+__device__ __forceinline__ void block(const BlockRef& cur, LAS char* lds, const int j0, const int NT, float* part) {
+    const int tid = opaque_tid(), wid = __builtin_amdgcn_readfirstlane(tid >> 6), lane = tid & 63, r32 = lane & 31, hi = lane >> 5;
     const int qlo = cur.P0 + wid * QBLK, qm = qlo + r32 - 4 * hi;
     LAS char* V_lds = lds; LAS char* K_lds = lds + 3 * SHM_V; LAS char* B_lds = lds + OFF_B;
     LAS float* wsl = (LAS float*)(lds + OFF_WS) + wid * 64; LAS float* li_l = wsl; LAS float* al_l = wsl + 32;
@@ -731,7 +782,7 @@
         { const int row = q >> 4, cp = q & 15, c = cp ^ (row & 7); kofs = row * HD + c * 8; }
         { const int st = q >> 5, kkl = (q >> 2) & 7, cq = q & 3, kk = (st >> 2) * 8 + kkl, c = (st & 3) * 32 + cq * 8, k = (kk & ~0xC) | ((kk & 4) << 1) | ((kk & 8) >> 1); vofs = k * HD + c; } }
     const bf16* Kh = cur.K; const bf16* Vh = cur.V; const float* Bh = cur.B;
-#define DMA_TILE(t_, kb_, vs_) do { const int k0_ = (t_) * KVBLK;                                                                                               \
+#define DMA_TILE(t_, kb_, vs_) do { const int k0_ = (j0 + (t_)) * KVBLK;                                                                                               \
         if (wid == 0) __builtin_amdgcn_global_load_lds((const unsigned*)(Bh + k0_ + lane), (LAS unsigned*)(B_lds + (kb_) * 256), 4, 0, 0);                 \
         _Pragma("unroll") for (int j_ = 0; j_ < 2; ++j_) __builtin_amdgcn_global_load_lds((const unsigned*)(Kh + (size_t)(k0_ + 32 * j_) * HD + kofs), (LAS unsigned*)(K_lds + (kb_) * SHM_K + (j_ * 8 + wid) * 1024), 16, 0, 0); \
         _Pragma("unroll") for (int j_ = 0; j_ < 2; ++j_) __builtin_amdgcn_global_load_lds((const unsigned*)(Vh + (size_t)(k0_ + 32 * j_) * HD + vofs), (LAS unsigned*)(V_lds + (vs_) * SHM_V + (j_ * 8 + wid) * 1024), 16, 0, 0); } while (0)
@@ -747,7 +798,7 @@
     const int vb0 = (int)(unsigned)(uintptr_t)V_lds + v_rd_base(lane);
 #define RESC(a) do { if (__any((a) < 1.f)) { if (hi == 0) al_l[r32] = (a); asm volatile("s_waitcnt lgkmcnt(0)" ::: "memory");              \
                      _Pragma("unroll") for (int d_ = 0; d_ < 4; ++d_) _Pragma("unroll") for (int r = 0; r < 16; ++r) o[d_][r] *= al_l[crow(r, hi)]; } } while (0)
-#define KBASE(t) ((t) * KVBLK)
+#define KBASE(t) ((j0 + (t)) * KVBLK)
 #define MASKT(P0_, P1_, t, kb_) do { const int kbs_ = KBASE(t); add_bias(P0_, P1_, B_lds + (kb_) * 256 + 16 * hi); if (kbs_ + KVBLK - 1 > qlo) mask_tile(P0_, P1_, qm - kbs_); } while (0)
     f32x16 pA0, pA1, pB0, pB1; float mnA, mnB, alA, alB; bf16x8 pa0, pa1, pa2, pa3;
     VMW(); __syncthreads();
@@ -773,6 +824,14 @@
     if (even) { vs = (vs == 2 ? 0 : vs + 1); MASKT(pB0, pB1, NT - 1, 1); partialSM(pB0, pB1, m_reg, mnB, alB); RESC(alB);
         finishSM(pB0, pB1, alB, l_reg, pa0, pa1, pa2, pa3); SBAR(); pv_tile<0>(o, vb0 + vs * SHM_V, pa0, pa1, pa2, pa3); }
     SBAR();
+    if (part != nullptr) {
+        if (hi == 0) { part[32768 + wid * QBLK + r32] = m_reg; part[32768 + 256 + wid * QBLK + r32] = l_reg; }
+        float* po = part + (size_t)(wid * QBLK) * HD + r32; asm volatile("" : "+v"(po));
+#pragma unroll
+        for (int r = 0; r < 16; ++r)
+#pragma unroll
+            for (int d0 = 0; d0 < 4; ++d0) *(GAS float*)(po + crow(r, hi) * HD + d0 * 32) = o[d0][r];
+    } else {
     if (hi == 0) li_l[r32] = l_reg; asm volatile("s_waitcnt lgkmcnt(0)" ::: "memory");
     float rli[16];
 #pragma unroll
@@ -783,6 +842,7 @@
 #pragma unroll
         for (int d0 = 0; d0 < 4; ++d0) { const float v = o[d0][r] * rli[r]; const float vn = __shfl_xor(v, 1);
             if ((r32 & 1) == 0) *(GAS unsigned*)(Ow + (size_t)orow * FW + d0 * 32) = cvt_pk_bf16(v, vn); } }
+    }
     __syncthreads();
 #undef RESC
 #undef KBASE
@@ -791,14 +851,34 @@
 #undef DMA_TILE
 }
 #undef VMW
-__device__ __forceinline__ BlockRef make_ref(unsigned char* ws, int L, int pass) {
-    const int xcd = L & 7, k = L >> 3, h = 2 * xcd + (k >> 4), x = k & 15, qb = pass ? 31 - x : x;
+__device__ __forceinline__ BlockRef make_ref(unsigned char* ws, int h, int qb) {
     BlockRef r; r.Q = (const bf16*)(ws + WS_QH) + ((size_t)h * S + (size_t)qb * QB) * HD; r.K = (const bf16*)(ws + WS_KH) + (size_t)h * S * HD; r.V = (const bf16*)(ws + WS_VH) + (size_t)h * S * HD;
     r.B = (const float*)(ws + WS_BK) + (size_t)h * S; r.O = (bf16*)(ws + WS_AO) + (size_t)qb * QB * FW + h * HD; r.P0 = qb * QB; return r;
 }
-__device__ __forceinline__ void attn_phase(unsigned char* ws, LAS char* lds, int G) {
-    for (int L = blockIdx.x; L < 256; L += G)
-        for (int pass = 0; pass < 2; ++pass) { const BlockRef cur = make_ref(ws, L, pass); block(cur, lds); }
+constexpr int TMAX = ATT_TMAX;
+__device__ __forceinline__ int pslot(int h, int qb, int p) { return h * 72 + (qb < 16 ? (qb - 8) * 2 : (qb < 24 ? 16 + (qb - 16) * 3 : 40 + (qb - 24) * 4)) + p; }
+__device__ __forceinline__ void run_att_entry(unsigned char* ws, LAS char* lds, int h, int ent) {
+    const int j0 = ent & 0xff, nt = (ent >> 8) & 0xff, qb = (ent >> 16) & 0xff, p = (ent >> 24) & 0xf, split = (ent >> 28) & 1;
+    const BlockRef cur = make_ref(ws, h, qb);
+    block(cur, lds, j0, nt, split ? (float*)(ws + WS_PART + (size_t)pslot(h, qb, p) * PART_BYTES) : (float*)nullptr);
+}
+__device__ __forceinline__ void combine_block(unsigned char* ws, int h, int qb, int tid) {
+    const int jlo = ((const int*)(ws + WS_JLO))[h * 32 + qb], n = 4 * (qb + 1) - jlo, P = (n + TMAX - 1) / TMAX;
+    if (P <= 1) return;
+    constexpr float C2 = 1.4426950408889634f * ATT_SCALE;
+    const float* base = (const float*)(ws + WS_PART + (size_t)pslot(h, qb, 0) * PART_BYTES);
+    const int c4 = tid & 31;
+#pragma unroll 2
+    for (int rr = 0; rr < 16; ++rr) { const int row = rr * 16 + (tid >> 5);
+        float mp[4], wp[4]; f32x4 ov[4]; float M = -3.0e38f;
+#pragma unroll
+        for (int p = 0; p < 4; ++p) if (p < P) { mp[p] = base[(size_t)p * (PART_BYTES / 4) + 32768 + row]; wp[p] = base[(size_t)p * (PART_BYTES / 4) + 32768 + 256 + row];
+            ov[p] = *(const f32x4*)(base + (size_t)p * (PART_BYTES / 4) + (size_t)row * HD + 4 * c4); M = fmaxf(M, mp[p]); }
+        float L = 0.f; f32x4 acc = {0.f, 0.f, 0.f, 0.f};
+#pragma unroll
+        for (int p = 0; p < 4; ++p) if (p < P) { const float w = exp2f((mp[p] - M) * C2); L += w * wp[p]; acc += ov[p] * w; }
+        acc = acc * (1.0f / L); u32x2 w; w.x = cvt_pk_bf16(acc.x, acc.y); w.y = cvt_pk_bf16(acc.z, acc.w);
+        *(u32x2*)((bf16*)(ws + WS_AO) + (size_t)(qb * QB + row) * FW + h * HD + 4 * c4) = w; }
 }
 #undef KSWZ
 #undef SBAR
@@ -875,6 +955,39 @@
 }
 
 
+constexpr int CONV_SLOT_ITEMS = 64, CONV_SLOTS = CI_LATE / CONV_SLOT_ITEMS;
+static_assert(CI_LATE % CONV_SLOT_ITEMS == 0, "conversion slots");
+__device__ __forceinline__ void ph_attn_queue(Ctx& C) {
+    LAS int* qword = (LAS int*)(C.lds + 131072 + 64);
+    unsigned* qbase = (unsigned*)(C.ws + WS_CTL) + CW_QCNT;
+    const int* lists = (const int*)(C.ws + WS_LIST);
+    const int x0 = (int)(xb_xcc_id() & 7u);
+    int it = 0;
+    for (int dx = 0; dx < 8; ++dx) {
+        const int x = (x0 + dx) & 7, hA = 15 - x, hB = x;
+        const int cA = __builtin_amdgcn_readfirstlane(lists[hA * 96]), cB = __builtin_amdgcn_readfirstlane(lists[hB * 96]);
+        const int nconv = LATE_CONV_IN_QUEUE ? (CONV_SLOTS - x + 7) / 8 : 0;
+        bool att_left = true, conv_left = nconv > 0;
+        while (att_left || conv_left) {
+            const bool want_conv = conv_left && (!att_left || (it % 3) == 2); ++it;
+            if (C.tid == 0) qword[0] = (int)__hip_atomic_fetch_add(qbase + 128 * x + (want_conv ? 64 : 0), 1u, __ATOMIC_RELAXED, __HIP_MEMORY_SCOPE_AGENT);
+            __syncthreads();
+            const int idx = __builtin_amdgcn_readfirstlane(qword[0]);
+            __syncthreads();
+            if (want_conv) {
+                if (idx >= nconv) { conv_left = false; continue; }
+                const int cs = idx * 8 + x; LAS char* scr = (LAS char*)(C.lds + C.wave * CONV_SCR); const int ln = opaque_tid() & 63;
+                for (int i = 0; i < CONV_SLOT_ITEMS / NWAVES; ++i) conv_late_item(C, cs * CONV_SLOT_ITEMS + i * NWAVES + C.wave, scr, ln);
+                __syncthreads();
+            } else {
+                if (idx >= cA + cB) { att_left = false; continue; }
+                const int h = idx < cA ? hA : hB, ent = __builtin_amdgcn_readfirstlane(lists[h * 96 + 1 + (idx < cA ? idx : idx - cA)]);
+                att::run_att_entry(C.ws, (LAS char*)C.lds, h, ent);
+            }
+        }
+    }
+}
+
 struct Args { const float* in[16]; float* out; unsigned char* ws; int ph_lo, ph_hi; };
 constexpr int N_PHASES = 12;
 #ifndef FAST_MASK_V
@@ -900,49 +1013,50 @@
     XcdBarrier bar = xcd_barrier_post((unsigned*)(C.ws + WS_CTL) + CW_BAR, MISC + 8);
 #define IN(k) (lo <= (k) && (k) < hi)
 #define SEAM(k) do { if (IN(k) && IN((k) + 1)) xcd_barrier(bar); } while (0)
-    if (IN(0)) ph_prologue(C);
+    { C.tid = opaque_tid(); C.lane = C.tid & 63; if (IN(0)) ph_prologue(C); }
     SEAM(0);
-    if (IN(1)) ph_ln1(C);
+    { C.tid = opaque_tid(); C.lane = C.tid & 63; if (IN(1)) ph_ln1(C); }
     SEAM(1);
-    if (IN(2)) { ph_flogit(C); __syncthreads();
+    { C.tid = opaque_tid(); C.lane = C.tid & 63; if (IN(2)) { ph_flogit(C); __syncthreads();
         if constexpr (FAST_MASK & 1) { pg8::Gemm g{WSP(bf16, WS_U), WSP(bf16, WS_WZ), S, NZ, D, D, 1 << 20, 0}; pg8::StaticOrder So; So.init(S, NZ, C.G, (int)blockIdx.x);
-            pg8::EpiZ E{C.ws, SIMPLE_ATTN ? WSP(bf16, WS_VT) : (bf16*)nullptr};
+            pg8::EpiZ E{C.ws, SIMPLE_ATTN ? WSP(bf16, WS_VT) : (bf16*)nullptr, (unsigned*)(C.ws + WS_CTL) + CW_NORM};
             pg8::gemm_phase<pg8::EpiZ, pg8::StaticOrder, true, true>(C.lds, g, So, E); }
         else { EZs E{WSP(bf16, WS_QH), WSP(bf16, WS_VT), WSP(bf16, WS_PP), WSP(bf16, WS_GA), WSP(bf16, WS_GP)};
-            sgemm_phase<false>(C, WSP(bf16, WS_U), D, WSP(bf16, WS_WZ), D, S, NZ, D, 1 << 30, 0, E); } }
+            sgemm_phase<false>(C, WSP(bf16, WS_U), D, WSP(bf16, WS_WZ), D, S, NZ, D, 1 << 30, 0, E); } } }
     SEAM(2);
-    if (IN(3)) ph_scan_pool(C);
+    { C.tid = opaque_tid(); C.lane = C.tid & 63; if (IN(3)) ph_scan_pool(C); }
     SEAM(3);
-    if (IN(4)) { if constexpr (SIMPLE_ATTN) ph_attn_simple(C); else att::attn_phase(C.ws, (LAS char*)C.lds, C.G); }
+    { C.tid = opaque_tid(); C.lane = C.tid & 63; if (IN(4)) ph_attn_queue(C); }
     SEAM(4);
-    if (IN(5)) {
+    { C.tid = opaque_tid(); C.lane = C.tid & 63; if (IN(5)) {
+        for (int c = blockIdx.x; c < 16 * 24; c += C.G) att::combine_block(C.ws, c / 24, 8 + c % 24, C.tid);
         if constexpr (FAST_MASK & 2) { pg8::Gemm g{WSP(bf16, WS_PL), WSP(bf16, WS_WP), S, D, 512, PW, 4, 512}; pg8::StaticOrder So; So.init(S, D, C.G, (int)blockIdx.x);
             pg8::EpiT E{WSP(bf16, WS_GP), WSP(float, WS_T)}; pg8::gemm_phase<pg8::EpiT, pg8::StaticOrder, true, true>(C.lds, g, So, E); }
-        else { ETs E{WSP(bf16, WS_GP), WSP(float, WS_T)}; sgemm_phase<false>(C, WSP(bf16, WS_PL), PW, WSP(bf16, WS_WP), 512, S, D, 512, 1024, 512, E); } }
+        else { ETs E{WSP(bf16, WS_GP), WSP(float, WS_T)}; sgemm_phase<false>(C, WSP(bf16, WS_PL), PW, WSP(bf16, WS_WP), 512, S, D, 512, 1024, 512, E); } } }
     SEAM(5);
-    if (IN(6)) {
+    { C.tid = opaque_tid(); C.lane = C.tid & 63; if (IN(6)) {
         if constexpr (FAST_MASK & 4) { pg8::Gemm g{WSP(bf16, WS_AO), WSP(bf16, WS_WA), S, D, FW, FW, 1 << 20, 0}; pg8::StaticOrder So; So.init(S, D, C.G, (int)blockIdx.x);
             pg8::EpiM E{WSP(bf16, WS_GA), WSP(float, WS_T), WSP(bf16, WS_MX)}; pg8::gemm_phase<pg8::EpiM, pg8::StaticOrder, true, true>(C.lds, g, So, E); }
-        else { EMs E{WSP(bf16, WS_GA), WSP(float, WS_T), WSP(bf16, WS_MX)}; sgemm_phase<false>(C, WSP(bf16, WS_AO), FW, WSP(bf16, WS_WA), FW, S, D, FW, 1 << 30, 0, E); } }
+        else { EMs E{WSP(bf16, WS_GA), WSP(float, WS_T), WSP(bf16, WS_MX)}; sgemm_phase<false>(C, WSP(bf16, WS_AO), FW, WSP(bf16, WS_WA), FW, S, D, FW, 1 << 30, 0, E); } } }
     SEAM(6);
-    if (IN(7)) {
+    { C.tid = opaque_tid(); C.lane = C.tid & 63; if (IN(7)) {
         if constexpr (FAST_MASK & 8) { pg8::Gemm g{WSP(bf16, WS_MX), WSP(bf16, WS_WO), S, D, D, D, 1 << 20, 0}; pg8::StaticOrder So; So.init(S, D, C.G, (int)blockIdx.x);
             pg8::EpiY E{C.x, WSP(float, WS_MOD) + 2 * D, WSP(float, WS_Y)}; pg8::gemm_phase<pg8::EpiY, pg8::StaticOrder, true, true>(C.lds, g, So, E); }
-        else { EYs E{C.x, WSP(float, WS_MOD) + 2 * D, WSP(float, WS_Y)}; sgemm_phase<false>(C, WSP(bf16, WS_MX), D, WSP(bf16, WS_WO), D, S, D, D, 1 << 30, 0, E); } }
+        else { EYs E{C.x, WSP(float, WS_MOD) + 2 * D, WSP(float, WS_Y)}; sgemm_phase<false>(C, WSP(bf16, WS_MX), D, WSP(bf16, WS_WO), D, S, D, D, 1 << 30, 0, E); } } }
     SEAM(7);
-    if (IN(8)) ph_ln_mid(C);
+    { C.tid = opaque_tid(); C.lane = C.tid & 63; if (IN(8)) ph_ln_mid(C); }
     SEAM(8);
-    if (IN(9)) {
+    { C.tid = opaque_tid(); C.lane = C.tid & 63; if (IN(9)) {
         if constexpr (FAST_MASK & 16) { pg8::Gemm g{WSP(bf16, WS_U), WSP(bf16, WS_WGU), S, NGU, D, D, 1 << 20, 0}; pg8::StaticOrder So; So.init(S, NGU, C.G, (int)blockIdx.x);
             pg8::EpiGU E{WSP(bf16, WS_ACT)}; pg8::gemm_phase<pg8::EpiGU, pg8::StaticOrder, true, true>(C.lds, g, So, E); }
-        else { EGUs E{WSP(bf16, WS_ACT)}; sgemm_phase<true>(C, WSP(bf16, WS_U), D, WSP(bf16, WS_WGU), D, S, NGU, D, 1 << 30, 0, E); } }
+        else { EGUs E{WSP(bf16, WS_ACT)}; sgemm_phase<true>(C, WSP(bf16, WS_U), D, WSP(bf16, WS_WGU), D, S, NGU, D, 1 << 30, 0, E); } } }
     SEAM(9);
-    if (IN(10)) {
+    { C.tid = opaque_tid(); C.lane = C.tid & 63; if (IN(10)) {
         if constexpr (FAST_MASK & 32) { pg8::Gemm g{WSP(bf16, WS_ACT), WSP(bf16, WS_WD), S, D, FFN, FFN, 1 << 20, 0}; pg8::StaticOrder So; So.init(S, D, C.G, (int)blockIdx.x);
             pg8::EpiY E{WSP(float, WS_X1), WSP(float, WS_MOD) + 5 * D, WSP(float, WS_Y)}; pg8::gemm_phase<pg8::EpiY, pg8::StaticOrder, true, true>(C.lds, g, So, E); }
-        else { EYs E{WSP(float, WS_X1), WSP(float, WS_MOD) + 5 * D, WSP(float, WS_Y)}; sgemm_phase<false>(C, WSP(bf16, WS_ACT), FFN, WSP(bf16, WS_WD), FFN, S, D, FFN, 1 << 30, 0, E); } }
+        else { EYs E{WSP(float, WS_X1), WSP(float, WS_MOD) + 5 * D, WSP(float, WS_Y)}; sgemm_phase<false>(C, WSP(bf16, WS_ACT), FFN, WSP(bf16, WS_WD), FFN, S, D, FFN, 1 << 30, 0, E); } } }
     SEAM(10);
-    if (IN(11)) ph_ln_final(C);
+    { C.tid = opaque_tid(); C.lane = C.tid & 63; if (IN(11)) ph_ln_final(C); }
 #undef SEAM
 #undef IN
 }
```

Result: faster. 3.676 ms (-3.0%).
